# Performance work log

Measured on AMD Instinct MI355X. Metric: run time of the kernel, lower is better.

## Reference

```python
"""Hybrid bidirectional encoder trunk: DEPTH layers of parallel head groups.

Each layer: h = RMSNorm(x); one combined input projection h @ w_in is split into
three branches (bidirectional S5 state-space group, 2-D neighbourhood attention,
LongNet-style dilated sliding-window attention), each with its own SiLU gate path.
The gated branch outputs are concatenated over head groups and passed through a
single output projection, then added to the residual. A final RMSNorm follows.

Inputs:  x (BATCH, SEQ, D_MODEL) float32 plus per-layer parameters (leading DEPTH axis)
         and one T5 relative-position bias table shared by all layers.
Output:  (BATCH, SEQ, D_MODEL)
"""
import jax, jax.numpy as jnp
from jax import lax
import numpy as np

D_MODEL = 1024
BATCH = 4
SEQ = 4096
DEPTH = 2

HEAD_DIM = 64
W_SSM = 512
W_NA = 512
W_DIL = 512
MIX_WIDTH = W_SSM + W_NA + W_DIL
SSM_GROUP = 16
SSM_GROUPS = W_SSM // SSM_GROUP
SSM_STATE = 64
N_DIRS = 2
NA_HEADS = W_NA // HEAD_DIM
DIL_HEADS = W_DIL // HEAD_DIM
GRID_W = 64
NA_MAX_ROWS = 8
NA_COLS = 16
DIL_PATTERNS = ((128, 1), (512, 4), (2048, 16))
DIL_PAD = 1024
Q_BLOCK = 128
T5_BUCKETS = 32
T5_MAX_DIST = 1024
DT_MIN = 1e-3
DT_MAX = 1e-1
RMS_EPS = 1e-6
NEG_INF = -1e30
IN_COLS = 2 * W_SSM + 4 * W_NA + 4 * W_DIL
SPLIT_SIZES = (W_SSM, W_SSM, W_NA, W_NA, W_NA, W_NA, W_DIL, W_DIL, W_DIL, W_DIL)


def rmsnorm(x, g):
    xf = x.astype(jnp.float32)
    y = xf * lax.rsqrt(jnp.mean(xf * xf, axis=-1, keepdims=True) + RMS_EPS)
    return (y * g.astype(jnp.float32)).astype(x.dtype)


def _t5_bucket(rel):
    """T5 bidirectional relative-position bucket for static integer offsets (key - query)."""
    nb = T5_BUCKETS // 2
    max_exact = nb // 2
    n = np.abs(rel)
    large = max_exact + (np.log(np.maximum(n, 1) / max_exact) / np.log(T5_MAX_DIST / max_exact)
                         * (nb - max_exact)).astype(np.int32)
    large = np.minimum(large, nb - 1)
    return (np.where(rel > 0, nb, 0) + np.where(n < max_exact, n, large)).astype(np.int32)


def _ssm_combine(left, right):
    a_l, b_l = left
    a_r, b_r = right
    return a_r * a_l, a_r * b_l + b_r


def ssm_branch(xa, lam_re, lam_im, log_dt, b_re, b_im, c_re, c_im, d_skip, glu_w, glu_b):
    """Bidirectional S5: groups of 16 channels drive a 64-dim complex diagonal state (MIMO)."""
    f32 = jnp.float32
    bsz, s, _ = xa.shape
    u = xa.astype(f32).reshape(bsz, s, SSM_GROUPS, SSM_GROUP)
    y = d_skip.astype(f32).reshape(SSM_GROUPS, SSM_GROUP) * u
    for direction in range(N_DIRS):
        lam = lax.complex(lam_re[direction].astype(f32), lam_im[direction].astype(f32))
        dt = jnp.exp(log_dt[direction].astype(f32))[:, None]
        lam_bar = jnp.exp(lam * dt)
        b = lax.complex(b_re[direction].astype(f32), b_im[direction].astype(f32))
        b_bar = ((lam_bar - 1.0) / lam)[..., None] * b
        bu = jnp.einsum('gpc,bsgc->bsgp', b_bar, u)
        decay = jnp.broadcast_to(lam_bar, bu.shape)
        _, h = lax.associative_scan(_ssm_combine, (decay, bu), axis=1, reverse=(direction == 1))
        c = lax.complex(c_re[direction].astype(f32), c_im[direction].astype(f32))
        y = y + jnp.einsum('gcp,bsgp->bsgc', c, h).real
    y = y.reshape(bsz, s, W_SSM)
    g = jax.nn.gelu(y)
    out = g * jax.nn.sigmoid(g @ glu_w.astype(f32) + glu_b.astype(f32))
    return out.astype(xa.dtype)


def na_branch(q, k, v, rpb):
    """2-D neighbourhood attention over the (ROWS, GRID_W) token grid, window wr x NA_COLS."""
    bsz, s, _ = q.shape
    rows = s // GRID_W
    wr = min(NA_MAX_ROWS, rows)

    def heads(t):
        return t.reshape(bsz, rows, GRID_W, NA_HEADS, HEAD_DIM).transpose(0, 3, 1, 2, 4)

    q5 = heads(q) * (HEAD_DIM ** -0.5)
    k5 = heads(k)
    v5 = heads(v)
    j = np.arange(GRID_W)
    col_start = np.clip(j - NA_COLS // 2, 0, GRID_W - NA_COLS)
    col_idx = col_start[:, None] + np.arange(NA_COLS)[None, :]
    col_rel = col_idx - j[:, None] + (NA_COLS - 1)
    rpb_cols = rpb[:, :, col_rel]

    def row_fn(r):
        rs = jnp.clip(r - wr // 2, 0, rows - wr)
        qr = lax.dynamic_index_in_dim(q5, r, axis=2, keepdims=False)
        kr = lax.dynamic_slice_in_dim(k5, rs, wr, axis=2)[:, :, :, col_idx]
        vr = lax.dynamic_slice_in_dim(v5, rs, wr, axis=2)[:, :, :, col_idx]
        row_rel = rs + jnp.arange(wr) - r + (NA_MAX_ROWS - 1)
        bias = jnp.take(rpb_cols, row_rel, axis=1).transpose(0, 2, 1, 3)
        logits = jnp.einsum('bhjd,bhrjcd->bhjrc', qr, kr).astype(jnp.float32) + bias.astype(jnp.float32)
        p = jax.nn.softmax(logits.reshape(bsz, NA_HEADS, GRID_W, wr * NA_COLS), axis=-1)
        p = p.reshape(logits.shape).astype(v.dtype)
        return jnp.einsum('bhjrc,bhrjcd->bhjd', p, vr)

    out = lax.map(row_fn, jnp.arange(rows))
    return out.transpose(1, 0, 3, 2, 4).reshape(bsz, s, W_NA)


def dilated_branch(q, k, v, t5_bias):
    """Centred dilated sliding-window attention, patterns merged by softmax denominators."""
    bsz, s, _ = q.shape

    def heads(t):
        return t.reshape(bsz, s, DIL_HEADS, HEAD_DIM).transpose(0, 2, 1, 3)

    pad = ((0, 0), (0, 0), (DIL_PAD, DIL_PAD), (0, 0))
    qh = heads(q) * (HEAD_DIM ** -0.5)
    kp = jnp.pad(heads(k), pad)
    vp = jnp.pad(heads(v), pad)
    qi = np.arange(Q_BLOCK)
    patterns = []
    for w, d in DIL_PATTERNS:
        half = (w // 2) // d
        steps = np.arange(-half, half + 1)
        rel = d * steps
        bias = t5_bias[_t5_bucket(rel)].T
        idx = qi[:, None] + d * (steps + half)[None, :]
        patterns.append((d, half, rel, idx, bias))

    def block_fn(s0):
        qb = lax.dynamic_slice_in_dim(qh, s0, Q_BLOCK, axis=2)
        lses, outs = [], []
        for d, half, rel, idx, bias in patterns:
            seg_len = Q_BLOCK + 2 * half * d
            start = s0 + DIL_PAD - half * d
            kg = lax.dynamic_slice_in_dim(kp, start, seg_len, axis=2)[:, :, idx]
            vg = lax.dynamic_slice_in_dim(vp, start, seg_len, axis=2)[:, :, idx]
            logits = jnp.einsum('bhqd,bhqkd->bhqk', qb, kg).astype(jnp.float32) + bias[:, None, :].astype(jnp.float32)
            pos = s0 + qi[:, None] + rel[None, :]
            logits = jnp.where((pos >= 0) & (pos < s), logits, NEG_INF)
            m = jnp.max(logits, axis=-1, keepdims=True)
            p = jnp.exp(logits - m)
            den = jnp.sum(p, axis=-1, keepdims=True)
            outs.append(jnp.einsum('bhqk,bhqkd->bhqd', p, vg.astype(jnp.float32)) / den)
            lses.append(m + jnp.log(den))
        wts = jax.nn.softmax(jnp.stack(lses), axis=0)
        return jnp.sum(wts * jnp.stack(outs), axis=0).astype(q.dtype)

    out = lax.map(block_fn, jnp.arange(s // Q_BLOCK) * Q_BLOCK)
    return out.transpose(1, 0, 3, 2, 4).reshape(bsz, s, W_DIL)


def setup_inputs(seed: int = 0) -> dict:
    key = jax.random.key(seed)
    ks = jax.random.split(key, 20)
    f32 = jnp.float32
    G, P, C = SSM_GROUPS, SSM_STATE, SSM_GROUP
    nrm = lambda k, shape, sc: jax.random.normal(k, shape, f32) * sc
    lam_im_base = jnp.pi * jnp.arange(P, dtype=f32)
    return {
        "x": nrm(ks[0], (BATCH, SEQ, D_MODEL), 1.0),
        "norm_g": 1.0 + nrm(ks[1], (DEPTH, D_MODEL), 0.02),
        "w_in": nrm(ks[2], (DEPTH, D_MODEL, IN_COLS), D_MODEL ** -0.5),
        "w_out": nrm(ks[3], (DEPTH, MIX_WIDTH, D_MODEL), MIX_WIDTH ** -0.5),
        "ssm_lam_re": -0.5 + nrm(ks[4], (DEPTH, N_DIRS, G, P), 0.01),
        "ssm_lam_im": lam_im_base + nrm(ks[5], (DEPTH, N_DIRS, G, P), 0.01),
        "ssm_log_dt": jax.random.uniform(ks[6], (DEPTH, N_DIRS, G), f32, np.log(DT_MIN), np.log(DT_MAX)),
        "ssm_b_re": nrm(ks[7], (DEPTH, N_DIRS, G, P, C), (2 * C) ** -0.5),
        "ssm_b_im": nrm(ks[8], (DEPTH, N_DIRS, G, P, C), (2 * C) ** -0.5),
        "ssm_c_re": nrm(ks[9], (DEPTH, N_DIRS, G, C, P), P ** -0.5),
        "ssm_c_im": nrm(ks[10], (DEPTH, N_DIRS, G, C, P), P ** -0.5),
        "ssm_d": nrm(ks[11], (DEPTH, W_SSM), 1.0),
        "glu_w": nrm(ks[12], (DEPTH, W_SSM, W_SSM), W_SSM ** -0.5),
        "glu_b": nrm(ks[13], (DEPTH, W_SSM), 0.01),
        "na_rpb": nrm(ks[14], (DEPTH, NA_HEADS, 2 * NA_MAX_ROWS - 1, 2 * NA_COLS - 1), 0.1),
        "t5_bias": nrm(ks[15], (T5_BUCKETS, DIL_HEADS), 0.1),
        "final_g": 1.0 + nrm(ks[16], (D_MODEL,), 0.02),
    }


def reference(x, norm_g, w_in, w_out, ssm_lam_re, ssm_lam_im, ssm_log_dt, ssm_b_re, ssm_b_im,
              ssm_c_re, ssm_c_im, ssm_d, glu_w, glu_b, na_rpb, t5_bias, final_g):
    split_points = [int(v) for v in np.cumsum(SPLIT_SIZES)[:-1]]
    for l in range(DEPTH):
        h = rmsnorm(x, norm_g[l])
        proj = h @ w_in[l]
        xa, za, qb, kb, vb, zb, qc, kc, vc, zc = jnp.split(proj, split_points, axis=-1)
        ya = ssm_branch(xa, ssm_lam_re[l], ssm_lam_im[l], ssm_log_dt[l], ssm_b_re[l], ssm_b_im[l],
                        ssm_c_re[l], ssm_c_im[l], ssm_d[l], glu_w[l], glu_b[l]) * jax.nn.silu(za)
        yb = na_branch(qb, kb, vb, na_rpb[l]) * jax.nn.silu(zb)
        yc = dilated_branch(qc, kc, vc, t5_bias) * jax.nn.silu(zc)
        x = x + jnp.concatenate([ya, yb, yc], axis=-1) @ w_out[l]
    return rmsnorm(x, final_g)
```

## Files before the change

kernel.hip:

```cpp
#include <hip/hip_runtime.h>
#include <cstdio>
#include <cstdint>
#include <cmath>

typedef unsigned short bf16_t;

constexpr int NB = 4, SEQ = 4096, DM = 1024, NTOK = NB * SEQ, DEPTH = 2;
constexpr int IN_COLS = 5120, MIXW = 1536;
constexpr float RMS_EPS = 1e-6f;
constexpr int LCH = 16;
constexpr int NCHUNK = SEQ / LCH;
constexpr int NCHUNK_TOT = NB * NCHUNK;
constexpr int PLD = 4608;
constexpr int PC_ZA = 0, PC_QB = 512, PC_QC = 1024, PC_KB = 1536, PC_VB = 2048, PC_ZB = 2560, PC_KC = 3072, PC_VC = 3584, PC_ZC = 4096;
__host__ __device__ __forceinline__ int inproj_src_col(int n) {
    if (n < 512) return n;
    const int pc = n - 512, s = pc >> 9;
    const int seg = (s == 0) ? 1 : (s == 1) ? 2 : (s == 2) ? 6 : (s == 3) ? 3 : (s == 4) ? 4 : (s == 5) ? 5 : (s == 6) ? 7 : (s == 7) ? 8 : 9;
    return seg * 512 + (pc & 511);
}

constexpr size_t OFF_CTL = 0;
constexpr size_t OFF_SS = 1u << 20;
constexpr size_t OFF_PROJ = 2u << 20;
constexpr size_t SZ_PROJ = (size_t)NTOK * PLD * 2;
constexpr size_t OFF_XAG = OFF_PROJ + SZ_PROJ;
constexpr size_t SZ_XAG = (size_t)32 * NCHUNK_TOT * 512 * 2;
constexpr size_t OFF_XB = OFF_XAG + SZ_XAG;
constexpr size_t SZ_XB = (size_t)NTOK * DM * 2;
constexpr size_t OFF_G = OFF_XB + SZ_XB;
constexpr size_t SZ_G = (size_t)NTOK * 512 * 2;
constexpr size_t OFF_W = OFF_G + SZ_G;
constexpr size_t WS_NEED_NAIVE = OFF_W;

__host__ __device__ __forceinline__ unsigned f2bf(float f) { unsigned u = __builtin_bit_cast(unsigned, f); return (u + 0x7fffu + ((u >> 16) & 1u)) >> 16; }
__host__ __device__ __forceinline__ float bf2f(bf16_t b) { return __builtin_bit_cast(float, (unsigned)b << 16); }

__device__ __forceinline__ int hw_lane() { int r; asm volatile("v_mbcnt_lo_u32_b32 %0, -1, 0\n\tv_mbcnt_hi_u32_b32 %0, -1, %0" : "=v"(r)); return r; }
namespace pg8 {
#define PG8_LAS __attribute__((address_space(3)))
typedef short bf16x8 __attribute__((ext_vector_type(8)));
typedef float f32x4 __attribute__((ext_vector_type(4)));
typedef unsigned u32x4 __attribute__((ext_vector_type(4)));
typedef unsigned u32x2 __attribute__((ext_vector_type(2)));
constexpr int BM = 256, BK = 64, HALF = 128, HTB = HALF * BK * 2  , STAGE_BYTES = 8 * HTB, NXCD = 8, WGM = 8;

__host__ __device__ __forceinline__ int lds_byte(int r, int c) { const int st = (r >> 4) * 2 + (c >> 5), rr = r & 15, cc = c & 31, ob = rr * 64 + cc * 2; return st * 1024 + (ob ^ (((ob >> 9) & 1) << 5)); }
__host__ __device__ __forceinline__ void stage_rc(int b, int& R, int& C) { const int st = b / 1024, sb = b % 1024, swz = sb ^ (((sb >> 9) & 1) << 5); R = (st >> 1) * 16 + swz / 64; C = (st & 1) * 32 + (swz % 64) / 2; }
__host__ __device__ __forceinline__ int perm32(int rho) { const int n = rho >> 4, i = rho & 15; return 8 * (i >> 2) + 4 * n + (i & 3); }

struct Unit { int pm, pn, bz; };
struct Gemm { const bf16_t* A; const bf16_t* Bt; int lda, ldb, K; size_t a_bz, b_bz; };

struct StaticOrder {
    int nM, nN, nwg, G, c;
    __host__ __device__ void init(int M, int N, int G_, int c_) { nM = M / BM; nN = N / BM; nwg = nM * nN; G = G_; c = c_; }
    __host__ __device__ bool next(int i, Unit& u) const {
        const long L = (long)i * G + c; if (L >= nwg) return false;
        int wgid = (int)L; { const int q = nwg / NXCD, r = nwg % NXCD, xcd = wgid % NXCD, off = wgid / NXCD; wgid = (xcd < r ? xcd * (q + 1) : r * (q + 1) + (xcd - r) * q) + off; }
        const int nig = WGM * nN, gid = wgid / nig, fm = gid * WGM, gsz = (nM - fm) < WGM ? (nM - fm) : WGM;
        u.pm = fm + ((wgid % nig) % gsz); u.pn = (wgid % nig) / gsz; u.bz = 0; return true;
    }
};
struct BatchOrder {
    int nM, nwg, G, c;
    __host__ __device__ void init(int nM_, int nBatch, int G_, int c_) { nM = nM_; nwg = nM_ * nBatch; G = G_; c = c_; }
    __host__ __device__ bool next(int i, Unit& u) const {
        const long L = (long)i * G + c; if (L >= nwg) return false;
        u.bz = (int)L >> 2; u.pm = (int)L & 3; u.pn = 0; return true;
    }
};

struct OneUnit { Unit u; __host__ __device__ bool next(int i, Unit& o) const { if (i != 0) return false; o = u; return true; } };

__device__ __forceinline__ unsigned cvt_pk_bf16(float lo, float hi) { unsigned r; asm volatile("v_cvt_pk_bf16_f32 %0, %1, %2" : "=v"(r) : "v"(lo), "v"(hi)); return r; }
__device__ __forceinline__ u32x4 pack8(const f32x4 v0, const f32x4 v1) { u32x4 w; w.x = cvt_pk_bf16(v0[0], v0[1]); w.y = cvt_pk_bf16(v0[2], v0[3]); w.z = cvt_pk_bf16(v1[0], v1[1]); w.w = cvt_pk_bf16(v1[2], v1[3]); return w; }
__device__ __forceinline__ float bfl(unsigned w) { return __builtin_bit_cast(float, w << 16); }
__device__ __forceinline__ float bfh(unsigned w) { return __builtin_bit_cast(float, w & 0xffff0000u); }


struct EpiInProj {
    static constexpr bool PERM = true, AFTER_DRAIN = false;
    const float* sspart; bf16_t* proj; bf16_t* xag;
    __device__ __forceinline__ void operator()(const f32x4 (&acc)[2][2][4][2], const Unit& u, int wr, int wc, int fr, int fq) const {
        const int row0 = u.pm * BM + wr * 64 + fr, colt = u.pn * BM + wc * 32 + 8 * fq;
#pragma unroll
        for (int ai = 0; ai < 2; ++ai)
#pragma unroll
            for (int m = 0; m < 4; ++m) {
                const int row = row0 + ai * HALF + m * 16;
                const f32x4* sp = (const f32x4*)(sspart + (size_t)row * 16);
                const f32x4 s0 = sp[0], s1 = sp[1], s2 = sp[2], s3 = sp[3];
                const float ss = (((s0[0] + s0[1]) + (s0[2] + s0[3])) + ((s1[0] + s1[1]) + (s1[2] + s1[3]))) + (((s2[0] + s2[1]) + (s2[2] + s2[3])) + ((s3[0] + s3[1]) + (s3[2] + s3[3])));
                const float rinv = rsqrtf(ss * (1.0f / DM) + RMS_EPS);
#pragma unroll
                for (int bj = 0; bj < 2; ++bj) {
                    const int col = colt + bj * HALF;
                    const u32x4 w = pack8(acc[ai][bj][m][0] * rinv, acc[ai][bj][m][1] * rinv);
                    bf16_t* dst = (u.pn < 2) ? xag + ((size_t)(col >> 4) * NCHUNK_TOT + (row >> 4)) * 512 + (row & 15) * 16 + (col & 15)
                                             : proj + (size_t)row * PLD + (col - 512);
                    *(u32x4*)dst = w;
                }
                asm volatile("" ::: "memory");
            }
    }
};
struct EpiE {
    static constexpr bool PERM = true, AFTER_DRAIN = false;
    float* E;
    __device__ __forceinline__ void operator()(const f32x4 (&acc)[2][2][4][2], const Unit& u, int wr, int wc, int fr, int fq) const {
        const int row0 = u.pm * BM + wr * 64 + fr, colt = wc * 32 + 8 * fq;
#pragma unroll
        for (int ai = 0; ai < 2; ++ai)
#pragma unroll
            for (int m = 0; m < 4; ++m) {
                float* rp = E + ((size_t)u.bz * NCHUNK_TOT + row0 + ai * HALF + m * 16) * 256 + colt;
#pragma unroll
                for (int bj = 0; bj < 2; ++bj) { *(f32x4*)(rp + bj * HALF) = acc[ai][bj][m][0]; *(f32x4*)(rp + bj * HALF + 4) = acc[ai][bj][m][1]; }
                asm volatile("" ::: "memory");
            }
    }
};
struct EpiY {
    static constexpr bool PERM = true, AFTER_DRAIN = false;
    bf16_t* G;
    __device__ __forceinline__ static float gelu(float y) {
        const float a = 0.7978845608028654f * (y + 0.044715f * y * y * y);
        return y * __builtin_amdgcn_rcpf(1.0f + __builtin_amdgcn_exp2f(-2.885390081777927f * a));
    }
    __device__ __forceinline__ void operator()(const f32x4 (&acc)[2][2][4][2], const Unit& u, int wr, int wc, int fr, int fq) const {
        const int row0 = u.pm * BM + wr * 64 + fr, colt = wc * 32 + 8 * fq;
#pragma unroll
        for (int ai = 0; ai < 2; ++ai)
#pragma unroll
            for (int m = 0; m < 4; ++m) {
                const int n = row0 + ai * HALF + m * 16;
#pragma unroll
                for (int bj = 0; bj < 2; ++bj) {
                    const int col = colt + bj * HALF, t = col >> 4, c0 = col & 15;
                    f32x4 v0 = acc[ai][bj][m][0], v1 = acc[ai][bj][m][1];
#pragma unroll
                    for (int e = 0; e < 4; ++e) { v0[e] = gelu(v0[e]); v1[e] = gelu(v1[e]); }
                    *(u32x4*)(G + ((size_t)n * 16 + t) * 512 + u.bz * 16 + c0) = pack8(v0, v1);
                }
                asm volatile("" ::: "memory");
            }
    }
};
struct EpiGlu {
    static constexpr bool PERM = true, AFTER_DRAIN = false;
    const bf16_t* G; const float* bias; bf16_t* proj; int dry;
    __device__ __forceinline__ static float sig(float v) { return __builtin_amdgcn_rcpf(1.0f + __builtin_amdgcn_exp2f(-1.4426950408889634f * v)); }
    __device__ __forceinline__ void operator()(const f32x4 (&acc)[2][2][4][2], const Unit& u, int wr, int wc, int fr, int fq) const {
        const int row0 = u.pm * BM + wr * 64 + fr, colt = u.pn * BM + wc * 32 + 8 * fq;
#pragma unroll
        for (int bj = 0; bj < 2; ++bj) {
            const int col = colt + bj * HALF;
            const f32x4 b0 = *(const f32x4*)(bias + col), b1 = *(const f32x4*)(bias + col + 4);
#pragma unroll
            for (int ai = 0; ai < 2; ++ai)
#pragma unroll
                for (int m = 0; m < 4; ++m) {
                    const int row = row0 + ai * HALF + m * 16;
                    const u32x4 gg = *(const u32x4*)(G + (size_t)row * 512 + col);
                    bf16_t* zp = proj + (size_t)row * PLD + PC_ZA + col;
                    const u32x4 zz = *(const u32x4*)zp;
                    const f32x4 a0 = acc[ai][bj][m][0] + b0, a1 = acc[ai][bj][m][1] + b1;
                    f32x4 o0, o1;
#pragma unroll
                    for (int e = 0; e < 4; ++e) {
                        const unsigned gw0 = gg[e >> 1], zw0 = zz[e >> 1], gw1 = gg[2 + (e >> 1)], zw1 = zz[2 + (e >> 1)];
                        const float g0 = (e & 1) ? bfh(gw0) : bfl(gw0), z0 = (e & 1) ? bfh(zw0) : bfl(zw0);
                        const float g1 = (e & 1) ? bfh(gw1) : bfl(gw1), z1 = (e & 1) ? bfh(zw1) : bfl(zw1);
                        o0[e] = g0 * sig(a0[e]) * (z0 * sig(z0)); o1[e] = g1 * sig(a1[e]) * (z1 * sig(z1));
                    }
                    if (!dry) *(u32x4*)zp = pack8(o0, o1); else asm volatile("" :: "v"(o0), "v"(o1));
                    asm volatile("" ::: "memory");
                }
        }
    }
};
struct EpiOutProj {
    static constexpr bool PERM = true, AFTER_DRAIN = false;
    const float* xold; float* xout; bf16_t* xb; float* sspart; int write_xb; int dry;
    __device__ __forceinline__ void operator()(const f32x4 (&acc)[2][2][4][2], const Unit& u, int wr, int wc, int fr, int fq) const {
        const int row0 = u.pm * BM + wr * 64 + fr, colt = u.pn * BM + wc * 32 + 8 * fq;
#pragma unroll
        for (int ai = 0; ai < 2; ++ai)
#pragma unroll
            for (int m = 0; m < 4; ++m) {
                const int row = row0 + ai * HALF + m * 16;
                float ssl = 0.f;
#pragma unroll
                for (int bj = 0; bj < 2; ++bj) {
                    const size_t off = (size_t)row * DM + colt + bj * HALF;
                    const f32x4 n0 = *(const f32x4*)(xold + off) + acc[ai][bj][m][0], n1 = *(const f32x4*)(xold + off + 4) + acc[ai][bj][m][1];
                    if (!dry) { *(f32x4*)(xout + off) = n0; *(f32x4*)(xout + off + 4) = n1;
                    if (write_xb) *(u32x4*)(xb + off) = pack8(n0, n1); }
                    ssl += ((n0[0] * n0[0] + n0[1] * n0[1]) + (n0[2] * n0[2] + n0[3] * n0[3])) + ((n1[0] * n1[0] + n1[1] * n1[1]) + (n1[2] * n1[2] + n1[3] * n1[3]));
                }
                ssl += __shfl_xor(ssl, 16); ssl += __shfl_xor(ssl, 32);
                if (fq == 0 && !dry) sspart[(size_t)row * 16 + u.pn * 4 + wc] = ssl; else asm volatile("" :: "v"(ssl));
                asm volatile("" ::: "memory");
            }
    }
};

template <class Epi, class Sched, bool ALIGN_EPI = true>
__device__ __forceinline__ void gemm_phase(PG8_LAS unsigned char* lds, const Gemm g, const Sched& S, const Epi& E, int wave_s) {
    int tid = wave_s * 64 + hw_lane(); asm volatile("" : "+v"(tid));
    const int wid = __builtin_amdgcn_readfirstlane(tid >> 6), lane = tid & 63, wr = wid >> 2, wc = wid & 3, fr = lane & 15, fq = lane >> 4;
    int K = g.K; asm volatile("" : "+s"(K));
    const int nt = K / BK;
    unsigned voffA[2], voffB[2];
#pragma unroll
    for (int i = 0; i < 2; ++i) { int R, C; stage_rc(tid * 16 + i * 8192, R, C); const int Rb = Epi::PERM ? ((R & ~31) + perm32(R & 31)) : R;
        voffA[i] = (unsigned)(R * g.lda + C) * 2u; voffB[i] = (unsigned)(Rb * g.ldb + C) * 2u; }
    const size_t kstep = (size_t)(BK * 2);
    const size_t hstepA = (size_t)HALF * g.lda * 2, hstepB = (size_t)HALF * g.ldb * 2;
    const unsigned ldsw = (unsigned)wid * 1024u;
    const int aoff = lds_byte(wr * 64 + fr, fq * 8), boff = lds_byte(wc * 32 + fr, fq * 8);
#define PG8_SA(b, h) (((b) * 2 + (h)) * HTB)
#define PG8_SB(b, h) ((4 + (b) * 2 + (h)) * HTB)
#define PG8_STAGE(bufoff, gbase, voff) do { _Pragma("unroll") for (int _i = 0; _i < 2; ++_i) \
        __builtin_amdgcn_global_load_lds((const unsigned*)((const char*)(gbase) + (voff)[_i]), (PG8_LAS unsigned*)(lds + (bufoff) + ldsw + _i * 8192), 16, 0, 0); } while (0)
#define PG8_LDA(dst, b, h) do { _Pragma("unroll") for (int m = 0; m < 4; ++m) _Pragma("unroll") for (int k = 0; k < 2; ++k) dst[m][k] = *(const PG8_LAS bf16x8*)(lds + PG8_SA(b, h) + aoff + m * 2048 + k * 1024); } while (0)
#define PG8_LDB(dst, b, h) do { _Pragma("unroll") for (int n = 0; n < 2; ++n) _Pragma("unroll") for (int k = 0; k < 2; ++k) dst[n][k] = *(const PG8_LAS bf16x8*)(lds + PG8_SB(b, h) + boff + n * 2048 + k * 1024); } while (0)
#define PG8_MMA(ai, bj, At, Bt) do { __builtin_amdgcn_s_setprio(1); _Pragma("unroll") for (int m = 0; m < 4; ++m) _Pragma("unroll") for (int n = 0; n < 2; ++n) _Pragma("unroll") for (int k = 0; k < 2; ++k) \
        acc[ai][bj][m][n] = __builtin_amdgcn_mfma_f32_16x16x32_bf16(Bt[n][k], At[m][k], acc[ai][bj][m][n], 0, 0, 0); __builtin_amdgcn_s_setprio(0); } while (0)
#define PG8_WAIT_V(n) asm volatile("s_waitcnt vmcnt(" #n ")" ::: "memory")
#define PG8_WAIT_L(n) asm volatile("s_waitcnt lgkmcnt(" #n ")" ::: "memory")
#define PG8_BAR __builtin_amdgcn_s_barrier()
#define PG8_SCHED __builtin_amdgcn_sched_barrier(0)
#define PG8_ABASE(u) ((const char*)g.A + ((size_t)(u).bz * g.a_bz + (size_t)(u).pm * BM * g.lda) * 2)
#define PG8_BBASE(u) ((const char*)g.Bt + ((size_t)(u).bz * g.b_bz + (size_t)(u).pn * BM * g.ldb) * 2)
    Unit cur, nxt; int ui = 0;
    if (!S.next(0, cur)) return;
    f32x4 acc[2][2][4][2];
#pragma unroll
    for (int a = 0; a < 2; ++a)
#pragma unroll
        for (int b = 0; b < 2; ++b)
#pragma unroll
            for (int m = 0; m < 4; ++m)
#pragma unroll
                for (int n = 0; n < 2; ++n) acc[a][b][m][n] = (f32x4){0.f, 0.f, 0.f, 0.f};
    bf16x8 At[4][2], B0[2][2], B1[2][2];
    const char* cA = PG8_ABASE(cur); const char* cB = PG8_BBASE(cur);
    PG8_STAGE(PG8_SB(0, 0), cB, voffB); PG8_STAGE(PG8_SB(0, 1), cB + hstepB, voffB); PG8_STAGE(PG8_SA(0, 0), cA, voffA); PG8_STAGE(PG8_SA(0, 1), cA + hstepA, voffA);
    if (wr == 1) PG8_BAR;
    PG8_WAIT_V(2); PG8_BAR;
    PG8_STAGE(PG8_SB(1, 0), cB + kstep, voffB); PG8_STAGE(PG8_SA(1, 0), cA + kstep, voffA); PG8_STAGE(PG8_SB(1, 1), cB + hstepB + kstep, voffB);
    PG8_WAIT_V(6); PG8_BAR;
    for (;;) {
        const bool has_next = S.next(ui + 1, nxt);
        const char* nA = has_next ? PG8_ABASE(nxt) : cA; const char* nB = has_next ? PG8_BBASE(nxt) : cB;
        for (int t = 0; t < nt; t += 2) {
            const bool last = (t == nt - 2);
            const char* a1 = cA + (size_t)(t + 1) * kstep;
            const char* a2 = last ? nA : cA + (size_t)(t + 2) * kstep; const char* b2 = last ? nB : cB + (size_t)(t + 2) * kstep;
            const char* a3 = a2 + kstep; const char* b3 = b2 + kstep;
            PG8_LDB(B0, 0, 0); PG8_LDB(B1, 0, 1); PG8_SCHED; PG8_LDA(At, 0, 0); PG8_STAGE(PG8_SA(1, 1), a1 + hstepA, voffA);
            PG8_WAIT_V(8); PG8_WAIT_L(0); PG8_BAR; PG8_MMA(0, 0, At, B0); PG8_MMA(0, 1, At, B1); PG8_BAR; PG8_SCHED;
            PG8_LDA(At, 0, 1); PG8_STAGE(PG8_SB(0, 0), b2, voffB); PG8_STAGE(PG8_SB(0, 1), b2 + hstepB, voffB); PG8_STAGE(PG8_SA(0, 0), a2, voffA);
            PG8_WAIT_V(8); PG8_WAIT_L(0); PG8_BAR; PG8_MMA(1, 0, At, B0); PG8_MMA(1, 1, At, B1); PG8_BAR; PG8_SCHED;
            PG8_LDB(B0, 1, 0); PG8_LDB(B1, 1, 1); PG8_SCHED; PG8_LDA(At, 1, 0); PG8_STAGE(PG8_SA(0, 1), a2 + hstepA, voffA);
            PG8_WAIT_V(8); PG8_WAIT_L(0); PG8_BAR; PG8_MMA(0, 0, At, B0); PG8_MMA(0, 1, At, B1); PG8_BAR; PG8_SCHED;
            PG8_LDA(At, 1, 1); PG8_STAGE(PG8_SB(1, 0), b3, voffB); PG8_STAGE(PG8_SB(1, 1), b3 + hstepB, voffB); PG8_STAGE(PG8_SA(1, 0), a3, voffA);
            PG8_WAIT_V(8); PG8_WAIT_L(0); PG8_BAR; PG8_MMA(1, 0, At, B0); PG8_MMA(1, 1, At, B1); PG8_BAR; PG8_SCHED;
        }
        if constexpr (ALIGN_EPI) { if (wr == 0) PG8_BAR; }
        E(acc, cur, wr, wc, fr, fq);
        if (!has_next) break;
#pragma unroll
        for (int a = 0; a < 2; ++a)
#pragma unroll
            for (int b = 0; b < 2; ++b)
#pragma unroll
                for (int m = 0; m < 4; ++m)
#pragma unroll
                    for (int n = 0; n < 2; ++n) acc[a][b][m][n] = (f32x4){0.f, 0.f, 0.f, 0.f};
        cur = nxt; cA = nA; cB = nB; ++ui;
        if constexpr (ALIGN_EPI) { if (wr == 1) PG8_BAR; }
    }
    PG8_WAIT_V(0);
    if constexpr (!ALIGN_EPI) { if (wr == 0) PG8_BAR; }
    PG8_BAR;
#undef PG8_SA
#undef PG8_SB
#undef PG8_STAGE
#undef PG8_LDA
#undef PG8_LDB
#undef PG8_MMA
#undef PG8_WAIT_V
#undef PG8_WAIT_L
#undef PG8_BAR
#undef PG8_SCHED
#undef PG8_ABASE
#undef PG8_BBASE
}
}
namespace att {
#define LAS __attribute__((address_space(3)))
typedef short bf16x8 __attribute__((ext_vector_type(8)));
typedef short s16x4 __attribute__((ext_vector_type(4)));
typedef float f32x4 __attribute__((ext_vector_type(4)));
typedef unsigned u32x4 __attribute__((ext_vector_type(4)));
typedef unsigned u32x2 __attribute__((ext_vector_type(2)));
typedef float f32x2_t __attribute__((ext_vector_type(2)));
typedef __bf16 bf16x2_t __attribute__((ext_vector_type(2)));
constexpr int VROW = 160;
constexpr int VTILE = 32 * VROW;
constexpr int WAVE_LDS = 2 * VTILE;
constexpr float C2 = 0.125f * 1.4426950408889634f;
constexpr float NEG = -1e30f, MFLOOR = -1e20f, THR = 8.0f;
constexpr int TBW = 640, TBOFF = 240;
constexpr int T5TB_F = 8 * 3 * TBW, T5S_F = 8 * 4 * TBW, RPBS_F = 2 * 4 * 8 * 15 * 64;

__device__ __forceinline__ unsigned cvtpk(float lo, float hi) { f32x2_t v = {lo, hi}; bf16x2_t b = __builtin_convertvector(v, bf16x2_t); return __builtin_bit_cast(unsigned, b); }
__device__ __forceinline__ s16x4 vtr(LAS const char* p) { typedef short v4i16_t __attribute__((ext_vector_type(4))); return __builtin_bit_cast(s16x4, __builtin_amdgcn_ds_read_tr16_b64_v4i16((LAS v4i16_t*)p)); }

__device__ __forceinline__ float max3f(float a, float b, float c) { float r; asm("v_max3_f32 %0, %1, %2, %3" : "=v"(r) : "v"(a), "v"(b), "v"(c)); return r; }
__device__ __forceinline__ float max2f(float a, float b) { float r; asm("v_max_f32_e32 %0, %1, %2" : "=v"(r) : "v"(a), "v"(b)); return r; }
struct State { float m, l; f32x4 acc[4]; };
struct Stage { bf16x8 k00, k01, k10, k11; u32x4 v0, v1, v2, v3; };
struct Bias { f32x4 b0, b1; };

__device__ __forceinline__ void softmax_pv(State& st, f32x4 t0, f32x4 t1, LAS const char* vt, int lane) {
    const float mloc = max2f(max3f(max3f(t0[0], t0[1], t0[2]), t0[3], t1[0]), max3f(t1[1], t1[2], t1[3]));
    if (__builtin_amdgcn_ballot_w64(mloc > st.m + THR) != 0ull) {
        float mx = max2f(mloc, __shfl_xor(mloc, 16)); mx = max2f(mx, __shfl_xor(mx, 32));
        const float mn = max2f(st.m, mx);
        const float alpha = __builtin_amdgcn_exp2f(st.m - mn);
        st.m = mn; st.l *= alpha;
#pragma unroll
        for (int mt = 0; mt < 4; ++mt) st.acc[mt] = st.acc[mt] * alpha;
    }
    const float mn = st.m;
    f32x4 p0, p1;
#pragma unroll
    for (int e = 0; e < 4; ++e) { p0[e] = __builtin_amdgcn_exp2f(t0[e] - mn); p1[e] = __builtin_amdgcn_exp2f(t1[e] - mn); }
    st.l += (((p0[0] + p0[1]) + (p0[2] + p0[3])) + ((p1[0] + p1[1]) + (p1[2] + p1[3])));
    u32x4 pw; pw.x = cvtpk(p0[0], p0[1]); pw.y = cvtpk(p0[2], p0[3]); pw.z = cvtpk(p1[0], p1[1]); pw.w = cvtpk(p1[2], p1[3]);
    const bf16x8 pb = __builtin_bit_cast(bf16x8, pw);
    const int g = lane >> 4, qq = (lane & 15) >> 2, pp = lane & 3;
    LAS const char* vb = vt + (4 * g + qq) * VROW + pp * 8;
#pragma unroll
    for (int mt = 0; mt < 4; ++mt) {
        const s16x4 lo = vtr(vb + mt * 32), hi = vtr(vb + 16 * VROW + mt * 32);
        const bf16x8 av = (bf16x8){lo[0], lo[1], lo[2], lo[3], hi[0], hi[1], hi[2], hi[3]};
        st.acc[mt] = __builtin_amdgcn_mfma_f32_16x16x32_bf16(av, pb, st.acc[mt], 0, 0, 0);
    }
}
__device__ __forceinline__ void write_v(const Stage& s, LAS char* vt, int lane) {
    LAS char* vw = vt + (lane >> 1) * VROW + (lane & 1) * 64;
    *(LAS u32x4*)vw = s.v0; *(LAS u32x4*)(vw + 16) = s.v1; *(LAS u32x4*)(vw + 32) = s.v2; *(LAS u32x4*)(vw + 48) = s.v3;
}
__device__ __forceinline__ void qk(const Stage& s, const Bias& bs, bf16x8 bq0, bf16x8 bq1, f32x4& t0, f32x4& t1) {
    f32x4 s0 = (f32x4){0.f, 0.f, 0.f, 0.f}, s1 = s0;
    s0 = __builtin_amdgcn_mfma_f32_16x16x32_bf16(s.k00, bq0, s0, 0, 0, 0); s0 = __builtin_amdgcn_mfma_f32_16x16x32_bf16(s.k01, bq1, s0, 0, 0, 0);
    s1 = __builtin_amdgcn_mfma_f32_16x16x32_bf16(s.k10, bq0, s1, 0, 0, 0); s1 = __builtin_amdgcn_mfma_f32_16x16x32_bf16(s.k11, bq1, s1, 0, 0, 0);
    t0 = s0 * C2 + bs.b0; t1 = s1 * C2 + bs.b1;
}

__device__ __forceinline__ void finish(State& st, bf16_t* outp  , const bf16_t* zp, int lane) {
    float l = st.l; l += __shfl_xor(l, 16); l += __shfl_xor(l, 32);
    const float rl = 1.0f / l;
    const int g = lane >> 4;
#pragma unroll
    for (int mt = 0; mt < 4; ++mt) {
        const u32x2 zz = *(const u32x2*)(zp + mt * 16 + 4 * g);
        float o[4];
#pragma unroll
        for (int e = 0; e < 4; ++e) {
            const unsigned zw = zz[e >> 1]; const float z = (e & 1) ? __builtin_bit_cast(float, zw & 0xffff0000u) : __builtin_bit_cast(float, zw << 16);
            const float sz = z * __builtin_amdgcn_rcpf(1.0f + __builtin_amdgcn_exp2f(-1.4426950408889634f * z));
            o[e] = st.acc[mt][e] * rl * sz;
        }
        u32x2 w; w.x = cvtpk(o[0], o[1]); w.y = cvtpk(o[2], o[3]);
        *(u32x2*)(outp + mt * 16 + 4 * g) = w;
    }
}

template <int V = 0>
__device__ __forceinline__ void dil_task(bf16_t* proj, const float* tbl, int task, LAS char* vbuf, int lane, bf16_t* dry = nullptr) {
    const int r = task & 15, qb = (task >> 4) & 15, h = (task >> 8) & 7, b = task >> 11;
    const int q = lane & 15, g = lane >> 4;
    const int qr = qb * 256 + r;
    bf16_t* pb_ = proj + (size_t)b * SEQ * PLD;
    const bf16_t* qp = pb_ + (size_t)(qr + 16 * q) * PLD + PC_QC + h * 64 + g * 8;
    const bf16x8 bq0 = *(const bf16x8*)qp, bq1 = *(const bf16x8*)(qp + 32);
    const char* kbase = (const char*)(pb_ + PC_KC + h * 64);
    const char* vbase = (const char*)(pb_ + PC_VC + h * 64);
    const unsigned klane = (unsigned)g * 16u, vlane = (unsigned)(lane & 1) * 64u;
    const int sv = lane >> 1;
    State st; st.m = MFLOOR; st.l = 0.f;
#pragma unroll
    for (int mt = 0; mt < 4; ++mt) st.acc[mt] = (f32x4){0.f, 0.f, 0.f, 0.f};
    const float* tb0 = tbl + T5TB_F + ((size_t)h * 4 + (q & 3)) * TBW + TBOFF + 4 * g - (q & ~3);
    const float* tb1 = tbl + ((size_t)h * 3 + 1) * TBW + TBOFF + 4 * g - 4 * q;
    const float* tb2 = tbl + ((size_t)h * 3 + 2) * TBW + TBOFF + 4 * g - 16 * q;

#define DIL_PARAMS(ks, d, pat, ul0) const int pat = ((ks) >= 5) + ((ks) >= 11), d = 16 >> (2 * pat), ul0 = ((ks) - (5 * pat + (pat >> 1))) * 32;
    auto issue = [&](int ks, Stage& s) {
        if (V == 1 && ks > 2) return;
        DIL_PARAMS(ks, d, pat, ul0);
        const int pbase = qr + d * (ul0 - 64);
        int p0 = pbase + d * q, p1 = p0 + 16 * d, pv = pbase + d * sv;
        p0 = p0 < 0 ? 0 : (p0 > SEQ - 1 ? SEQ - 1 : p0); p1 = p1 < 0 ? 0 : (p1 > SEQ - 1 ? SEQ - 1 : p1); pv = pv < 0 ? 0 : (pv > SEQ - 1 ? SEQ - 1 : pv);
        const char* ka = kbase + ((unsigned)p0 * (unsigned)(PLD * 2) + klane); const char* kb = kbase + ((unsigned)p1 * (unsigned)(PLD * 2) + klane);
        const char* va = vbase + ((unsigned)pv * (unsigned)(PLD * 2) + vlane);
        if (V != 4 && V != 5) { s.k00 = *(const bf16x8*)ka; s.k01 = *(const bf16x8*)(ka + 64); s.k10 = *(const bf16x8*)kb; s.k11 = *(const bf16x8*)(kb + 64); }
        if (V != 3 && V != 5) { s.v0 = *(const u32x4*)va; s.v1 = *(const u32x4*)(va + 16); s.v2 = *(const u32x4*)(va + 32); s.v3 = *(const u32x4*)(va + 48); }
    };
    auto issue_b = [&](int ks, Bias& bs) {
        if (V == 1 && ks > 1) return;
        if (V == 3 || V == 4) return;
        DIL_PARAMS(ks, d, pat, ul0); (void)d;
        const float* tp = (pat == 0 ? tb0 : (pat == 1 ? tb1 : tb2)) + ul0;
        bs.b0 = *(const f32x4*)tp; bs.b1 = *(const f32x4*)(tp + 16);
    };
    auto compute = [&](int ks, const Stage& s, const Bias& bs) {
        if (V == 3) { asm volatile("" :: "v"(s.k00), "v"(s.k01), "v"(s.k10), "v"(s.k11)); return; }
        if (V == 4) { asm volatile("" :: "v"(s.v0), "v"(s.v1), "v"(s.v2), "v"(s.v3)); return; }
        if (V == 5) { asm volatile("" :: "v"(bs.b0), "v"(bs.b1)); return; }
        if (V == 2) { asm volatile("" :: "v"(s.k00), "v"(s.k01), "v"(s.k10), "v"(s.k11), "v"(s.v0), "v"(s.v1), "v"(s.v2), "v"(s.v3), "v"(bs.b0), "v"(bs.b1)); return; }
        LAS char* vt = vbuf + (ks & 1) * VTILE;
        write_v(s, vt, lane);
        f32x4 t0, t1; qk(s, bs, bq0, bq1, t0, t1);
        {
            DIL_PARAMS(ks, d, pat, ul0); (void)pat;
            const int pbase = qr + d * (ul0 - 64);
            if (pbase < 0 || pbase + 31 * d > SEQ - 1) {
                const int pk = pbase + d * 4 * g;
#pragma unroll
                for (int x = 0; x < 4; ++x) { if ((unsigned)(pk + d * x) >= (unsigned)SEQ) t0[x] = NEG; if ((unsigned)(pk + d * (16 + x)) >= (unsigned)SEQ) t1[x] = NEG; }
            }
        }
        softmax_pv(st, t0, t1, vt, lane);
    };
    Stage A, B, C, D;
    Bias X, Y;
    issue(0, A); issue(1, B); issue(2, C); issue_b(0, X);
#pragma unroll 1
    for (int ks = 0; ks < 20; ks += 4) {
        issue(ks + 3, D); issue_b(ks + 1, Y); compute(ks, A, X);
        issue(ks + 4, A); issue_b(ks + 2, X); compute(ks + 1, B, Y);
        issue(ks + 5, B); issue_b(ks + 3, Y); compute(ks + 2, C, X);
        issue(ks + 6, C); issue_b(ks + 4, X); compute(ks + 3, D, Y);
    }
    issue_b(21, Y); compute(20, A, X); issue_b(22, X); compute(21, B, Y); compute(22, C, X);
#undef DIL_PARAMS
    bf16_t* outp = dry ? dry + ((size_t)task * 16 + q) * 64 : pb_ + (size_t)(qr + 16 * q) * PLD + PC_QC + h * 64;
    finish(st, outp, pb_ + (size_t)(qr + 16 * q) * PLD + PC_ZC + h * 64, lane);
}

__device__ __forceinline__ void na_task(bf16_t* proj, const float* rpbs, int task, LAS char* vbuf, int lane, bf16_t* dry = nullptr) {
    const int jt = task & 3, r = (task >> 2) & 63, h = (task >> 8) & 7, b = task >> 11;
    const int q = lane & 15, g = lane >> 4;
    const int j0 = 16 * jt, j = j0 + q;
    int w0 = j0 - 8; w0 = w0 < 0 ? 0 : (w0 > 32 ? 32 : w0);
    int rs = r - 4; rs = rs < 0 ? 0 : (rs > 56 ? 56 : rs);
    int cs = j - 8; cs = cs < 0 ? 0 : (cs > 48 ? 48 : cs);
    bf16_t* pb_ = proj + (size_t)b * SEQ * PLD;
    const size_t tq = (size_t)(r * 64 + j);
    const bf16_t* qp = pb_ + tq * PLD + PC_QB + h * 64 + g * 8;
    const bf16x8 bq0 = *(const bf16x8*)qp, bq1 = *(const bf16x8*)(qp + 32);
    const char* kbase = (const char*)(pb_ + (size_t)(rs * 64 + w0) * PLD + PC_KB + h * 64);
    const char* vbase = (const char*)(pb_ + (size_t)(rs * 64 + w0) * PLD + PC_VB + h * 64);
    const int sv = lane >> 1;
    const unsigned koff = (unsigned)q * (unsigned)(PLD * 2) + (unsigned)g * 16u, voff = (unsigned)sv * (unsigned)(PLD * 2) + (unsigned)(lane & 1) * 64u;
    const int col = w0 - j + 32, c4 = col & 3;
    const float* tb = rpbs + (((size_t)c4 * 8 + h) * 15 + (rs - r + 7)) * 64 + (col - c4) + 4 * g;
    State st; st.m = MFLOOR; st.l = 0.f;
#pragma unroll
    for (int mt = 0; mt < 4; ++mt) st.acc[mt] = (f32x4){0.f, 0.f, 0.f, 0.f};
    const int kc0 = w0 + 4 * g - cs;
    auto issue = [&](int ks, Stage& s) {
        const char* ka = kbase + (size_t)ks * (64 * PLD * 2) + koff; const char* kb = ka + 16 * PLD * 2; const char* va = vbase + (size_t)ks * (64 * PLD * 2) + voff;
        s.k00 = *(const bf16x8*)ka; s.k01 = *(const bf16x8*)(ka + 64); s.k10 = *(const bf16x8*)kb; s.k11 = *(const bf16x8*)(kb + 64);
        s.v0 = *(const u32x4*)va; s.v1 = *(const u32x4*)(va + 16); s.v2 = *(const u32x4*)(va + 32); s.v3 = *(const u32x4*)(va + 48);
    };
    auto issue_b = [&](int ks, Bias& bs) { const float* tp = tb + ks * 64; bs.b0 = *(const f32x4*)tp; bs.b1 = *(const f32x4*)(tp + 16); };
    auto compute = [&](int ks, const Stage& s, const Bias& bs) {
        LAS char* vt = vbuf + (ks & 1) * VTILE;
        write_v(s, vt, lane);
        f32x4 t0, t1; qk(s, bs, bq0, bq1, t0, t1);
#pragma unroll
        for (int x = 0; x < 4; ++x) { if ((unsigned)(kc0 + x) >= 16u) t0[x] = NEG; if ((unsigned)(kc0 + 16 + x) >= 16u) t1[x] = NEG; }
        softmax_pv(st, t0, t1, vt, lane);
    };
    Stage A, B, C, D;
    Bias X, Y;
    issue(0, A); issue(1, B); issue(2, C); issue_b(0, X);
    issue(3, D); issue_b(1, Y); compute(0, A, X);
    issue(4, A); issue_b(2, X); compute(1, B, Y);
    issue(5, B); issue_b(3, Y); compute(2, C, X);
    issue(6, C); issue_b(4, X); compute(3, D, Y);
    issue(7, D); issue_b(5, Y); compute(4, A, X);
    issue_b(6, X); compute(5, B, Y); issue_b(7, Y); compute(6, C, X); compute(7, D, Y);
    finish(st, dry ? dry + ((size_t)task * 16 + q) * 64 : pb_ + tq * PLD + PC_QB + h * 64, pb_ + tq * PLD + PC_ZB + h * 64, lane);
}

constexpr int NA_IMG = 480 * 128;
__device__ __forceinline__ int fK(int kidx) { return (kidx >> 1) & 7; }
__device__ __forceinline__ int fV(int kidx) { return ((kidx >> 1) & 3) * 2; }
constexpr int DIL_IMG = 400 * 128;
struct QF { bf16x8 q0, q1; };
struct LdsBases { LAS const char* ka; LAS const char* kb; LAS const char* v[4]; };
__device__ __forceinline__ LdsBases lds_bases(LAS const char* Kimg, LAS const char* Vimg, int k0  , int v0k  , int lane) {
    const int g = lane >> 4, pp = lane & 3, ch = pp >> 1; LdsBases b;
    b.ka = Kimg + k0 * 128 + ((g ^ fK(k0)) * 16); b.kb = Kimg + k0 * 128 + (((4 + g) ^ fK(k0)) * 16);
    const int f0 = fV(v0k);
#pragma unroll
    for (int mt = 0; mt < 4; ++mt) b.v[mt] = Vimg + v0k * 128 + (pp & 1) * 8 + (((mt * 2 + ch) ^ f0) * 16);
    return b;
}
template <class MF>
__device__ __forceinline__ void lds_step(State& st, const QF& qf, const LdsBases& B, int so, const Bias& bs, MF maskfn) {
    const bf16x8 a00 = *(LAS const bf16x8*)(B.ka + so), a01 = *(LAS const bf16x8*)(B.kb + so);
    const bf16x8 a10 = *(LAS const bf16x8*)(B.ka + so + 2048), a11 = *(LAS const bf16x8*)(B.kb + so + 2048);
    f32x4 s0 = (f32x4){0.f, 0.f, 0.f, 0.f}, s1 = s0;
    s0 = __builtin_amdgcn_mfma_f32_16x16x32_bf16(a00, qf.q0, s0, 0, 0, 0); s0 = __builtin_amdgcn_mfma_f32_16x16x32_bf16(a01, qf.q1, s0, 0, 0, 0);
    s1 = __builtin_amdgcn_mfma_f32_16x16x32_bf16(a10, qf.q0, s1, 0, 0, 0); s1 = __builtin_amdgcn_mfma_f32_16x16x32_bf16(a11, qf.q1, s1, 0, 0, 0);
    f32x4 t0 = s0 * C2 + bs.b0, t1 = s1 * C2 + bs.b1;
    maskfn(t0, t1);
    const float mloc = max2f(max3f(max3f(t0[0], t0[1], t0[2]), t0[3], t1[0]), max3f(t1[1], t1[2], t1[3]));
    if (__builtin_amdgcn_ballot_w64(mloc > st.m + THR) != 0ull) {
        float mx = max2f(mloc, __shfl_xor(mloc, 16)); mx = max2f(mx, __shfl_xor(mx, 32));
        const float mn = max2f(st.m, mx); const float alpha = __builtin_amdgcn_exp2f(st.m - mn);
        st.m = mn; st.l *= alpha;
#pragma unroll
        for (int mt = 0; mt < 4; ++mt) st.acc[mt] = st.acc[mt] * alpha;
    }
    const float mn = st.m; f32x4 p0, p1;
#pragma unroll
    for (int e = 0; e < 4; ++e) { p0[e] = __builtin_amdgcn_exp2f(t0[e] - mn); p1[e] = __builtin_amdgcn_exp2f(t1[e] - mn); }
    st.l += (((p0[0] + p0[1]) + (p0[2] + p0[3])) + ((p1[0] + p1[1]) + (p1[2] + p1[3])));
    u32x4 pw; pw.x = cvtpk(p0[0], p0[1]); pw.y = cvtpk(p0[2], p0[3]); pw.z = cvtpk(p1[0], p1[1]); pw.w = cvtpk(p1[2], p1[3]);
    const bf16x8 pb = __builtin_bit_cast(bf16x8, pw);
#pragma unroll
    for (int mt = 0; mt < 4; ++mt) {
        const s16x4 lo = vtr(B.v[mt] + so), hi = vtr(B.v[mt] + so + 2048);
        const bf16x8 av = (bf16x8){lo[0], lo[1], lo[2], lo[3], hi[0], hi[1], hi[2], hi[3]};
        st.acc[mt] = __builtin_amdgcn_mfma_f32_16x16x32_bf16(av, pb, st.acc[mt], 0, 0, 0);
    }
}
__device__ __forceinline__ void na_block_task(bf16_t* proj, const float* rpbs, int bt, LAS char* lds, int wave, bf16_t* dry) {
    int lane = hw_lane();
    const int jt = bt & 3, rb = (bt >> 2) & 7, h = (bt >> 5) & 7, b = bt >> 8;
    const int r0 = 8 * rb, j0 = 16 * jt;
    int w0 = j0 - 8; w0 = w0 < 0 ? 0 : (w0 > 32 ? 32 : w0);
    int Rb = r0 - 4; Rb = Rb < 0 ? 0 : Rb;
    int Re = r0 + 3; Re = Re > 56 ? 56 : Re; Re += 8;
    const int nins = (Re - Rb) * 4;
    bf16_t* pb_ = proj + (size_t)b * SEQ * PLD;
    LAS char* Kimg = lds; LAS char* Vimg = lds + NA_IMG;
    {
        const int kl = lane >> 3, c = lane & 7;
        for (int ii = wave; ii < nins; ii += 8) {
            const int key = 8 * ii + kl, rl = key >> 5, col = key & 31;
            const bf16_t* row = pb_ + (size_t)((Rb + rl) * 64 + w0 + col) * PLD + h * 64;
            __builtin_amdgcn_global_load_lds((const unsigned*)(row + PC_KB + ((c ^ fK(key)) * 8)), (LAS unsigned*)(Kimg + ii * 1024), 16, 0, 0);
            __builtin_amdgcn_global_load_lds((const unsigned*)(row + PC_VB + ((c ^ fV(key)) * 8)), (LAS unsigned*)(Vimg + ii * 1024), 16, 0, 0);
        }
    }
    const int q = lane & 15, g = lane >> 4, qq = q >> 2, pp = lane & 3;
    const int r = r0 + wave, j = j0 + q;
    int rs = r - 4; rs = rs < 0 ? 0 : (rs > 56 ? 56 : rs);
    int cs = j - 8; cs = cs < 0 ? 0 : (cs > 48 ? 48 : cs);
    const size_t tq = (size_t)(r * 64 + j);
    const bf16_t* qp = pb_ + tq * PLD + PC_QB + h * 64 + g * 8;
    const bf16x8 bq0 = *(const bf16x8*)qp, bq1 = *(const bf16x8*)(qp + 32);
    const int col = w0 - j + 32, c4 = col & 3;
    const float* tb = rpbs + (((size_t)c4 * 8 + h) * 15 + (rs - r + 7)) * 64 + (col - c4) + 4 * g;
    const int kc0 = w0 + 4 * g - cs;
    State st; st.m = MFLOOR; st.l = 0.f;
#pragma unroll
    for (int mt = 0; mt < 4; ++mt) st.acc[mt] = (f32x4){0.f, 0.f, 0.f, 0.f};
    Bias bs; bs.b0 = *(const f32x4*)tb; bs.b1 = *(const f32x4*)(tb + 16);
    __syncthreads();
    const int kbase = (rs - Rb) * 32;
    const LdsBases Bn = lds_bases(Kimg, Vimg, kbase + q, kbase + 4 * g + qq, lane);
    QF qf; qf.q0 = bq0; qf.q1 = bq1;
    auto mk = [=](f32x4& t0, f32x4& t1) {
#pragma unroll
        for (int x = 0; x < 4; ++x) { if ((unsigned)(kc0 + x) >= 16u) t0[x] = NEG; if ((unsigned)(kc0 + 16 + x) >= 16u) t1[x] = NEG; } };
#pragma unroll 2
    for (int ks = 0; ks < 8; ++ks) {
        Bias nb = bs; if (ks + 1 < 8) { const float* tp = tb + (ks + 1) * 64; nb.b0 = *(const f32x4*)tp; nb.b1 = *(const f32x4*)(tp + 16); }
        lds_step(st, qf, Bn, ks * 4096, bs, mk);
        bs = nb;
    }
    finish(st, dry ? dry + (((size_t)bt * 8 + wave) * 16 + q) * 64 : pb_ + tq * PLD + PC_QB + h * 64, pb_ + tq * PLD + PC_ZB + h * 64, lane);
    __syncthreads();
}

template <class PF>
__device__ __forceinline__ void stage_keys(bf16_t* pb_, int h, int kcol, int vcol, int nkeys, PF posfn, LAS char* Kimg, LAS char* Vimg, int lane, int wave) {
    const int kl = lane >> 3, c = lane & 7;
    for (int ii = wave; ii < nkeys / 8; ii += 8) {
        const int key = 8 * ii + kl; int pos = posfn(key); pos = pos < 0 ? 0 : (pos > SEQ - 1 ? SEQ - 1 : pos);
        const bf16_t* row = pb_ + (size_t)pos * PLD + h * 64;
        __builtin_amdgcn_global_load_lds((const unsigned*)(row + kcol + ((c ^ fK(key)) * 8)), (LAS unsigned*)(Kimg + ii * 1024), 16, 0, 0);
        __builtin_amdgcn_global_load_lds((const unsigned*)(row + vcol + ((c ^ fV(key)) * 8)), (LAS unsigned*)(Vimg + ii * 1024), 16, 0, 0);
    }
}
template <int VAR = 0>
__device__ __forceinline__ void dil_block_task(bf16_t* proj, const float* tbl, int bt, LAS char* lds, int wave, bf16_t* dry) {
    int lane = hw_lane();
    const int qb = bt & 15, h = (bt >> 4) & 7, b = bt >> 7;
    const int q = lane & 15, g = lane >> 4, qq = q >> 2;
    const int q0 = qb * 256;
    const int ra = 4 * (wave >> 1) + (wave & 1), rb = ra + 2;
    bf16_t* pb_ = proj + (size_t)b * SEQ * PLD;
    LAS char* Kimg = lds; LAS char* Vimg = lds + DIL_IMG;
    if (VAR != 4) stage_keys(pb_, h, PC_KC, PC_VC, 400, [&](int k) { return q0 - 64 + k; }, Kimg, Vimg, lane, wave);
    QF qa, qbf;
    { const bf16_t* qp = pb_ + (size_t)(q0 + ra + 16 * q) * PLD + PC_QC + h * 64 + g * 8; qa.q0 = *(const bf16x8*)qp; qa.q1 = *(const bf16x8*)(qp + 32);
      qp += 2 * PLD; qbf.q0 = *(const bf16x8*)qp; qbf.q1 = *(const bf16x8*)(qp + 32); }
    State sa, sb; sa.m = MFLOOR; sa.l = 0.f; sb.m = MFLOOR; sb.l = 0.f;
#pragma unroll
    for (int mt = 0; mt < 4; ++mt) { sa.acc[mt] = (f32x4){0.f, 0.f, 0.f, 0.f}; sb.acc[mt] = (f32x4){0.f, 0.f, 0.f, 0.f}; }
    const unsigned to2 = (unsigned)((h * 3 + 2) * TBW + TBOFF + 4 * g - 16 * q);
    __syncthreads();
    {
        const bool needm = (q0 - 64 < 0) || (q0 + 15 + 383 - 64 > SEQ - 1);
        const LdsBases Ba = lds_bases(Kimg, Vimg, ra + q, ra + 4 * g + qq, lane), Bb = lds_bases(Kimg, Vimg, rb + q, rb + 4 * g + qq, lane);
#pragma unroll 2
        for (int ks = 0; ks < (VAR == 3 ? 0 : 12); ++ks) {
            Bias bs; bs.b0 = *(const f32x4*)(tbl + (to2 + (unsigned)(ks * 32))); bs.b1 = *(const f32x4*)(tbl + (to2 + (unsigned)(ks * 32 + 16)));
            const int u0 = ks * 32;
            auto mk = [&](int pk) { return [=](f32x4& t0, f32x4& t1) { if (needm) {
#pragma unroll
                for (int x = 0; x < 4; ++x) { if ((unsigned)(pk + x) >= (unsigned)SEQ) t0[x] = NEG; if ((unsigned)(pk + 16 + x) >= (unsigned)SEQ) t1[x] = NEG; } } }; };
            lds_step(sa, qa, Ba, ks * 4096, bs, mk(q0 + ra + u0 - 64 + 4 * g));
            lds_step(sb, qbf, Bb, ks * 4096, bs, mk(q0 + rb + u0 - 64 + 4 * g));
        }
    }
    __syncthreads();
    asm volatile("" : "+v"(lane));
#pragma unroll 1
    for (int t = 0; t < (VAR == 2 ? 0 : 2); ++t) {
        const int q = lane & 15, g = lane >> 4, qq = q >> 2;
        const unsigned to1 = (unsigned)((h * 3 + 1) * TBW + TBOFF + 4 * g - 4 * q);
        const int c0 = 2 * t;
        if (VAR != 4) stage_keys(pb_, h, PC_KC, PC_VC, 392, [&](int k) { const int cl = k >= 196 ? 1 : 0; return q0 - 256 + c0 + cl + 4 * (k - 196 * cl); }, Kimg, Vimg, lane, wave);
        const int r = t == 0 ? ra : rb, cl = r & 1, kb = cl * 196 + (r >> 2);
        const bool needm = (q0 - 256 < 0) || (q0 + 15 + 4 * 127 > SEQ - 1);
        const LdsBases Bc = lds_bases(Kimg, Vimg, kb + q, kb + 4 * g + qq, lane);
        __syncthreads();
#pragma unroll 2
        for (int ks = 0; ks < 6; ++ks) {
            Bias bs; bs.b0 = *(const f32x4*)(tbl + (to1 + (unsigned)(ks * 32))); bs.b1 = *(const f32x4*)(tbl + (to1 + (unsigned)(ks * 32 + 16)));
            const int u0 = ks * 32;
            const int pk = q0 + r + 4 * (u0 - 64 + 4 * g);
            auto mk = [=](f32x4& t0, f32x4& t1) { if (needm) {
#pragma unroll
                for (int x = 0; x < 4; ++x) { if ((unsigned)(pk + 4 * x) >= (unsigned)SEQ) t0[x] = NEG; if ((unsigned)(pk + 4 * (16 + x)) >= (unsigned)SEQ) t1[x] = NEG; } } };
            if (t == 0) lds_step(sa, qa, Bc, ks * 4096, bs, mk);
            else        lds_step(sb, qbf, Bc, ks * 4096, bs, mk);
        }
        __syncthreads();
    }
    lane = hw_lane();
    {
    const int q = lane & 15, g = lane >> 4, qq = q >> 2;
    LAS char* wbuf = lds + wave * 16384;
    const char* kbase = (const char*)(pb_ + PC_KC + h * 64); const char* vbase = (const char*)(pb_ + PC_VC + h * 64);
    const int kl = lane >> 3, c = lane & 7;
    const unsigned to0 = (unsigned)(T5TB_F + (h * 4 + (q & 3)) * TBW + TBOFF + 4 * g - (q & ~3));
    struct RowStage { u32x4 k[4], v[4]; };
#pragma unroll 1
    for (int t = 0; t < (VAR == 1 ? 0 : 2); ++t) {
        const int qr = q0 + (t == 0 ? ra : rb);
        auto issue = [&](int ks, RowStage& s, Bias& bsn) {
            const int pbase = qr + 16 * (ks * 32 - 64);
#pragma unroll
            for (int i = 0; i < 4; ++i) { int pos = pbase + 16 * (8 * i + kl); pos = pos < 0 ? 0 : (pos > SEQ - 1 ? SEQ - 1 : pos);
                const unsigned off = (unsigned)pos * (unsigned)(PLD * 2) + (unsigned)c * 16u;
                s.k[i] = *(const u32x4*)(kbase + off); s.v[i] = *(const u32x4*)(vbase + off); }
            bsn.b0 = *(const f32x4*)(tbl + (to0 + (unsigned)(ks * 32))); bsn.b1 = *(const f32x4*)(tbl + (to0 + (unsigned)(ks * 32 + 16)));
        };
        auto compute = [&](int ks, const RowStage& s, const Bias& bsn, State& st, const QF& qf) {
            LAS char* Kw = wbuf + (ks & 1) * 8192; LAS char* Vw = Kw + 4096;
#pragma unroll
            for (int i = 0; i < 4; ++i) { const int key = 8 * i + kl;
                *(LAS u32x4*)(Kw + key * 128 + ((c ^ fK(key)) * 16)) = s.k[i]; *(LAS u32x4*)(Vw + key * 128 + ((c ^ fV(key)) * 16)) = s.v[i]; }
            const LdsBases Bw = lds_bases(Kw, Vw, q, 4 * g + qq, lane);
            const int pbase = qr + 16 * (ks * 32 - 64); const bool needm = pbase < 0 || pbase + 31 * 16 > SEQ - 1; const int pk = pbase + 64 * g;
            lds_step(st, qf, Bw, 0, bsn, [=](f32x4& t0, f32x4& t1) { if (needm) {
#pragma unroll
                for (int x = 0; x < 4; ++x) { if ((unsigned)(pk + 16 * x) >= (unsigned)SEQ) t0[x] = NEG; if ((unsigned)(pk + 16 * (16 + x)) >= (unsigned)SEQ) t1[x] = NEG; } } });
        };
        RowStage A, B; Bias X, Y;
        issue(0, A, X); issue(1, B, Y);
        compute(0, A, X, sa, qa); issue(2, A, X); compute(1, B, Y, sa, qa); issue(3, B, Y); compute(2, A, X, sa, qa); issue(4, A, X); compute(3, B, Y, sa, qa); compute(4, A, X, sa, qa);
        { const State ts = sa; sa = sb; sb = ts; const QF tq = qa; qa = qbf; qbf = tq; }
    }
    }
    asm volatile("" : "+v"(lane));
    { const int q = lane & 15;
    finish(sa, dry ? dry + (((size_t)bt * 16 + ra) * 16 + q) * 64 : pb_ + (size_t)(q0 + ra + 16 * q) * PLD + PC_QC + h * 64, pb_ + (size_t)(q0 + ra + 16 * q) * PLD + PC_ZC + h * 64, lane);
    finish(sb, dry ? dry + (((size_t)bt * 16 + rb) * 16 + q) * 64 : pb_ + (size_t)(q0 + rb + 16 * q) * PLD + PC_QC + h * 64, pb_ + (size_t)(q0 + rb + 16 * q) * PLD + PC_ZC + h * 64, lane); }
    __syncthreads();
}
#undef LAS
}
constexpr int NWAVES = 8;
#define GAS __attribute__((address_space(1)))
#define LAS __attribute__((address_space(3)))
typedef unsigned v4u __attribute__((ext_vector_type(4)));
typedef float f32x4 __attribute__((ext_vector_type(4)));
typedef GAS unsigned gu32;
#define RLX_AGENT __ATOMIC_RELAXED, __HIP_MEMORY_SCOPE_AGENT

constexpr size_t SZ_WINT = (size_t)IN_COLS * DM * 2, SZ_WOUTT = (size_t)DM * MIXW * 2, SZ_GLUT = 512 * 512 * 2, SZ_TM = (size_t)32 * 256 * 512 * 2, SZ_MS = (size_t)32 * 256 * 256 * 2;
constexpr size_t OFF_WOUTT0 = OFF_W, OFF_WOUTT1 = OFF_WOUTT0 + SZ_WOUTT, OFF_WINT1 = OFF_WOUTT1 + SZ_WOUTT, OFF_GLUT1 = OFF_WINT1 + SZ_WINT, OFF_TM1 = OFF_GLUT1 + SZ_GLUT, OFF_MS1 = OFF_TM1 + SZ_TM;
constexpr size_t WS_NEED = OFF_MS1 + SZ_MS;
constexpr size_t DO_WINT0 = 0, DO_GLUT0 = DO_WINT0 + SZ_WINT, DO_TM0 = DO_GLUT0 + SZ_GLUT, DO_MS0 = DO_TM0 + SZ_TM;
static_assert(DO_MS0 + SZ_MS <= (size_t)NTOK * DM * 4, "layer-0 tables fit in d_out");
static_assert(WS_NEED <= (size_t)256 * 1024 * 1024, "workspace map fits 256 MiB");
constexpr size_t CTL_ZERO_BYTES = 262144;
constexpr int CW_BAR = 1024;
constexpr int CW_WORK = 256;
constexpr int CW_YDONE = 512;
constexpr size_t OFF_T5TB = 524288;
constexpr size_t OFF_RPBS = OFF_T5TB + (size_t)(att::T5TB_F + att::T5S_F) * 4;
static_assert(OFF_RPBS + (size_t)att::RPBS_F * 4 <= OFF_SS, "small tables fit in the control MiB");

constexpr int RING_BYTES = 131072;
constexpr int MISC_OFF = RING_BYTES;
constexpr int LDS_BYTES = 147456;
static_assert(NWAVES * att::WAVE_LDS <= RING_BYTES && 2 * att::NA_IMG <= RING_BYTES && 2 * att::DIL_IMG <= RING_BYTES, "attention LDS");

#define XB_TMO      128
#define XB_XCNT(j)  (256  + 64 * (j))
#define XB_XSUB(j)  (1280 + 64 * (j))
#define XB_XGEN(j)  (2304 + 64 * (j))
#define XB_TOP      3328
#define XB_TOPGEN   3392
#define XCD_BAR_WORDS 3456
#define XB_SPIN_CAP (1u << 18)
__device__ __forceinline__ unsigned xb_ld(unsigned* p)              { return __hip_atomic_load(p, __ATOMIC_RELAXED, __HIP_MEMORY_SCOPE_AGENT); }
__device__ __forceinline__ unsigned xb_add(unsigned* p, unsigned v) { return __hip_atomic_fetch_add(p, v, __ATOMIC_RELAXED, __HIP_MEMORY_SCOPE_AGENT); }
__device__ __forceinline__ unsigned xb_xcc_id() { return (unsigned)__builtin_amdgcn_s_getreg((3 << 11) | 20) & 0xFu; }
#define XB_SPIN(cond, bar) do { unsigned _sp = 0; while (cond) { __builtin_amdgcn_s_sleep(1); \
    if ((++_sp & 255u) == 0u) { if (xb_ld(&(bar)[XB_TMO])) break; if (_sp > XB_SPIN_CAP) { atomicAdd(&(bar)[XB_TMO], 1u); break; } } } } while (0)
struct XcdBarrier { unsigned* bar; unsigned x; volatile LAS unsigned* st; };
__device__ __forceinline__ XcdBarrier xcd_barrier_post(unsigned* bar, volatile LAS unsigned* st, int wave_s) {
    XcdBarrier b; b.bar = bar; b.x = xb_xcc_id(); b.st = st;
    if (wave_s == 0 && hw_lane() == 0) (void)xb_add(&bar[XB_XCNT(b.x)], 1u);
    return b;
}
__device__ __forceinline__ void xcd_barrier_complete(unsigned* bar, unsigned x, unsigned& nloc, unsigned& nx) {
    const unsigned G = gridDim.x * gridDim.y * gridDim.z;
    unsigned sum, cnt, mine, sp = 0u;
    for (;;) {
        sum = 0u; cnt = 0u; mine = 0u;
#pragma unroll
        for (unsigned j = 0; j < 16; ++j) { const unsigned c = xb_ld(&bar[XB_XCNT(j)]); sum += c; cnt += (c > 0u) ? 1u : 0u; mine = (j == x) ? c : mine; }
        if (sum == G) break;
        __builtin_amdgcn_s_sleep(1);
        if ((++sp & 255u) == 0u) { if (xb_ld(&bar[XB_TMO])) break; if (sp > XB_SPIN_CAP) { atomicAdd(&bar[XB_TMO], 1u); break; } }
    }
    nloc = mine > 0u ? mine : 1u; nx = cnt > 0u ? cnt : 1u;
}
__device__ __forceinline__ void xcd_barrier(const XcdBarrier& b, int wave_s) {
    asm volatile("s_waitcnt vmcnt(0)" ::: "memory");
    __syncthreads();
    if (wave_s == 0 && hw_lane() == 0) {
        unsigned* bar = b.bar;
        __builtin_amdgcn_s_waitcnt(0);
        unsigned nloc = b.st[0], nx = b.st[1];
        if (nloc == 0u) { xcd_barrier_complete(bar, b.x, nloc, nx); b.st[0] = nloc; b.st[1] = nx; }
        const unsigned old = xb_add(&bar[XB_XSUB(b.x)], 1u);
        const unsigned gen = old / nloc;
        if (old + 1u == (gen + 1u) * nloc) {
            __builtin_amdgcn_fence(__ATOMIC_RELEASE, "agent");
            asm volatile("s_waitcnt vmcnt(0)" ::: "memory");
            const unsigned og = xb_add(&bar[XB_TOP], 1u);
            const unsigned tg = og / nx;
            if (og + 1u == (tg + 1u) * nx) xb_add(&bar[XB_TOPGEN], 1u);
            else XB_SPIN(xb_ld(&bar[XB_TOPGEN]) == tg, bar);
            __builtin_amdgcn_fence(__ATOMIC_ACQUIRE, "agent");
            xb_add(&bar[XB_XGEN(b.x)], 1u);
            asm volatile("s_waitcnt vmcnt(0)" ::: "memory");
        } else {
            XB_SPIN(xb_ld(&bar[XB_XGEN(b.x)]) == gen, bar);
            __builtin_amdgcn_fence(__ATOMIC_ACQUIRE, "agent");
            asm volatile("s_waitcnt vmcnt(0)" ::: "memory");
        }
    }
    __syncthreads();
}

struct Args { const float* in[17]; float* out; unsigned char* ws; int ph_lo, ph_hi; int li, skip; };

__device__ __forceinline__ float wave_sum(float v) {
#pragma unroll
    for (int o = 1; o < 64; o <<= 1) v += __shfl_xor(v, o);
    return v;
}
__device__ __forceinline__ unsigned pk2(float lo, float hi) { return f2bf(lo) | (f2bf(hi) << 16); }

__device__ __forceinline__ void p0_transpose_item(const float* W, int K, int Nsrc, bf16_t* WT, int k0, int n0s, int n0d, const float* kscale, LAS float* scr, int lane) {
    float tv[32];
#pragma unroll
    for (int i = 0; i < 32; ++i) { const int kk = 2 * i + (lane >> 5); tv[i] = W[(size_t)(k0 + kk) * Nsrc + n0s + (lane & 31)]; }
    const float ksc = kscale ? kscale[k0 + lane] : 1.f;
#pragma unroll
    for (int i = 0; i < 32; ++i) { const int kk = 2 * i + (lane >> 5); scr[kk * 33 + (lane & 31)] = tv[i] * __shfl(ksc, kk); }
    asm volatile("s_waitcnt lgkmcnt(0)" ::: "memory");
    const int c = lane & 7;
#pragma unroll
    for (int j = 0; j < 4; ++j) { const int n = (lane >> 3) + 8 * j; const LAS float* s = scr + (8 * c) * 33 + n;
        v4u o; o.x = pk2(s[0 * 33], s[1 * 33]); o.y = pk2(s[2 * 33], s[3 * 33]); o.z = pk2(s[4 * 33], s[5 * 33]); o.w = pk2(s[6 * 33], s[7 * 33]);
        *(v4u*)(WT + (size_t)(n0d + n) * K + k0 + 8 * c) = o; }
    asm volatile("s_waitcnt lgkmcnt(0)" ::: "memory");
}
__device__ __forceinline__ void p0_xrow(const float* xrow, bf16_t* orow, float* ssrow, int lane) {
    const f32x4* xr = (const f32x4*)xrow + lane;
    f32x4 v[4]; float s = 0.f;
#pragma unroll
    for (int j = 0; j < 4; ++j) { v[j] = xr[64 * j]; s += (v[j].x * v[j].x + v[j].y * v[j].y) + (v[j].z * v[j].z + v[j].w * v[j].w); }
    s = wave_sum(s);
    unsigned long long* o8 = (unsigned long long*)orow + lane;
#pragma unroll
    for (int j = 0; j < 4; ++j) o8[64 * j] = (unsigned long long)pk2(v[j].x, v[j].y) | ((unsigned long long)pk2(v[j].z, v[j].w) << 32);
    if (lane < 16) ssrow[lane] = lane == 0 ? s : 0.f;
}
__device__ __forceinline__ int t5_bucket_dev(int rel) {
    const int n = rel < 0 ? -rel : rel;
    const int large = 8 + (n >= 15) + (n >= 27) + (n >= 50) + (n >= 91) + (n >= 166) + (n >= 305) + (n >= 559);
    return (rel > 0 ? 16 : 0) + (n < 8 ? n : large);
}
__device__ __forceinline__ void p0_ssm_tables(const Args& a, int l, int g, int d, bf16_t* TM, bf16_t* Ms, LAS float* scr, int wave_s) {
    int tid = wave_s * 64 + hw_lane(); asm volatile("" : "+v"(tid));
    LAS float* pw = scr;
    LAS float* fc = pw + 64 * 17 * 2;
    LAS float* Cc = fc + 2 * 64 * 2;
    LAS float* Bb = Cc + 2048;
    LAS float* C2 = Bb + 2048;
    LAS float* B2 = C2 + 2048;
    LAS float* Kt = B2 + 2048;
    const float* lam_re = a.in[4]; const float* lam_im = a.in[5]; const float* log_dt = a.in[6];
    const float* b_re = a.in[7]; const float* b_im = a.in[8]; const float* c_re = a.in[9]; const float* c_im = a.in[10]; const float* dskip = a.in[11];
    const int pg = (l * 2 + d) * 32 + g, pg2 = (l * 2 + (1 - d)) * 32 + g;
    if (tid < 128) {
        const int o = tid >> 6, p = tid & 63, pgx = o == 0 ? pg : pg2;
        const float lre = lam_re[pgx * 64 + p], lim = lam_im[pgx * 64 + p], dt = expf(log_dt[pgx]);
        const float er = expf(lre * dt), lbr = er * cosf(lim * dt), lbi = er * sinf(lim * dt);
        const float nr = lbr - 1.f, ni = lbi, den = lre * lre + lim * lim;
        fc[(o * 64 + p) * 2] = (nr * lre + ni * lim) / den; fc[(o * 64 + p) * 2 + 1] = (ni * lre - nr * lim) / den;
        if (o == 0) { float wr = 1.f, wi = 0.f;
            for (int k = 0; k <= 16; ++k) { pw[(p * 17 + k) * 2] = wr; pw[(p * 17 + k) * 2 + 1] = wi; const float t = wr * lbr - wi * lbi; wi = wr * lbi + wi * lbr; wr = t; } }
    }
    __syncthreads();
    for (int i = tid; i < 1024; i += NWAVES * 64) {
        Cc[i * 2] = c_re[(size_t)pg * 1024 + i]; Cc[i * 2 + 1] = c_im[(size_t)pg * 1024 + i];
        { const int p = i >> 4; const float br = b_re[(size_t)pg * 1024 + i], bi = b_im[(size_t)pg * 1024 + i], fr = fc[p * 2], fi = fc[p * 2 + 1];
          Bb[i * 2] = fr * br - fi * bi; Bb[i * 2 + 1] = fr * bi + fi * br; }
        if (d == 0) {
            C2[i * 2] = c_re[(size_t)pg2 * 1024 + i]; C2[i * 2 + 1] = c_im[(size_t)pg2 * 1024 + i];
            const int p = i >> 4; const float br = b_re[(size_t)pg2 * 1024 + i], bi = b_im[(size_t)pg2 * 1024 + i], fr = fc[(64 + p) * 2], fi = fc[(64 + p) * 2 + 1];
            B2[i * 2] = fr * br - fi * bi; B2[i * 2 + 1] = fr * bi + fi * br; }
    }
    __syncthreads();
    {
        const int kh = tid >> 8, c = (tid >> 4) & 15, cp = tid & 15;
        float Kk[8];
#pragma unroll
        for (int k = 0; k < 8; ++k) Kk[k] = 0.f;
        float k0o = 0.f;
#pragma unroll 2
        for (int p = 0; p < 64; ++p) {
            const float Cr = Cc[(c * 64 + p) * 2], Ci = Cc[(c * 64 + p) * 2 + 1], br = Bb[(p * 16 + cp) * 2], bi = Bb[(p * 16 + cp) * 2 + 1];
            const LAS float* pwp = pw + (p * 17 + kh * 8) * 2;
#pragma unroll
            for (int k = 0; k < 8; ++k) { const float pr = pwp[2 * k], pi = pwp[2 * k + 1]; const float wr = Cr * pr - Ci * pi, wi = Cr * pi + Ci * pr; Kk[k] += wr * br - wi * bi; }
            if (d == 0 && kh == 0) k0o += C2[(c * 64 + p) * 2] * B2[(p * 16 + cp) * 2] - C2[(c * 64 + p) * 2 + 1] * B2[(p * 16 + cp) * 2 + 1];
        }
#pragma unroll
        for (int k = 0; k < 8; ++k) Kt[(kh * 8 + k) * 256 + c * 16 + cp] = Kk[k];
        if (d == 0 && kh == 0) Kt[16 * 256 + c * 16 + cp] = k0o;
    }
    __syncthreads();
    for (int idx = tid; idx < 256 * 128; idx += NWAVES * 64) {
        const int row = idx >> 7, col = (idx & 127) * 2, t = row >> 4, cc = row & 15, s_ = col >> 4, c2 = col & 15;
        const int k = d == 0 ? t - s_ : s_ - t;
        if (k < 0 || (d == 1 && k == 0)) continue;
        float v0 = Kt[k * 256 + cc * 16 + c2], v1 = Kt[k * 256 + cc * 16 + c2 + 1];
        if (k == 0) { v0 += Kt[16 * 256 + cc * 16 + c2]; v1 += Kt[16 * 256 + cc * 16 + c2 + 1];
            const float dd = dskip[l * 512 + g * 16 + cc]; if (c2 == cc) v0 += dd; if (c2 + 1 == cc) v1 += dd; }
        *(unsigned*)(TM + (size_t)row * 512 + col) = pk2(v0, v1);
    }
    {
        const int p = tid & 63, cq = tid >> 6;
#pragma unroll
        for (int h2 = 0; h2 < 2; ++h2) { const int c = cq + 8 * h2; const float Cr = Cc[(c * 64 + p) * 2], Ci = Cc[(c * 64 + p) * 2 + 1];
#pragma unroll 4
            for (int e = 1; e <= 16; ++e) { const float pr = pw[(p * 17 + e) * 2], pi = pw[(p * 17 + e) * 2 + 1]; const float wr = Cr * pr - Ci * pi, wi = Cr * pi + Ci * pr;
                const int t = d == 0 ? e - 1 : 16 - e; bf16_t* rowp = TM + (size_t)(t * 16 + c) * 512 + 256 + d * 128 + p;
                rowp[0] = (bf16_t)f2bf(wr); rowp[64] = (bf16_t)f2bf(-wi); } }
    }
    {
        const int sc = tid & 255, e = sc >> 4, cp = sc & 15, ph = tid >> 8, s_ = d == 0 ? 15 - e : e;
#pragma unroll 4
        for (int it = 0; it < 32; ++it) { const int p = ph + 2 * it; const float pr = pw[(p * 17 + e) * 2], pi = pw[(p * 17 + e) * 2 + 1], br = Bb[(p * 16 + cp) * 2], bi = Bb[(p * 16 + cp) * 2 + 1];
            Ms[(size_t)(d * 128 + p) * 256 + s_ * 16 + cp] = (bf16_t)f2bf(pr * br - pi * bi); Ms[(size_t)(d * 128 + 64 + p) * 256 + s_ * 16 + cp] = (bf16_t)f2bf(pr * bi + pi * br); }
    }
    __syncthreads();
}

constexpr int N_PHASES = 8;
__global__ void __launch_bounds__(NWAVES * 64, 2) mega_fwd(Args args) {
    extern __shared__ __attribute__((aligned(16))) unsigned char lds_raw[];
    LAS unsigned char* lds = (LAS unsigned char*)lds_raw;
    volatile LAS unsigned* MISC = (volatile LAS unsigned*)(lds + MISC_OFF);
    const int wave_s = __builtin_amdgcn_readfirstlane((int)threadIdx.x >> 6);
#define PHASE_LANES int lane = hw_lane(); asm volatile("" : "+v"(lane)); const int wave = wave_s; const int ptid = wave * 64 + lane; (void)ptid;
    const int G = gridDim.x; int vcu; { const int bx = blockIdx.x; vcu = (G % 8 == 0) ? (bx % 8) * (G / 8) + bx / 8 : bx; }
    unsigned char* ws = args.ws; unsigned char* dout = (unsigned char*)args.out;
    unsigned* ctl = (unsigned*)(ws + OFF_CTL);
    if (wave_s == 0) { const int l0 = hw_lane(); if (l0 < 32) MISC[l0] = 0u; }
    __syncthreads();
    XcdBarrier bar = xcd_barrier_post(ctl + CW_BAR + args.li * XCD_BAR_WORDS, MISC + 8, wave_s);
    const int lo = args.ph_lo, hi = args.ph_hi;
#ifndef REP_P0
#define REP_P0 1
#endif
#ifndef REP_INPROJ
#define REP_INPROJ 1
#endif
#ifndef REP_EG
#define REP_EG 1
#endif
#ifndef DRY_NA
#define DRY_NA 0
#endif
#ifndef DRY_DIL
#define DRY_DIL 0
#endif
#ifndef REP_SCAN
#define REP_SCAN 1
#endif
#ifndef REP_Y
#define REP_Y 1
#endif
#ifndef DRYVAR
#define DRYVAR 0
#endif
#ifndef CT_SKIP
#define CT_SKIP 0
#endif
#ifndef PHASE_MASK
#define PHASE_MASK 0xff
#endif
#define INR(k) (lo <= (k) && (k) < hi)
#define IN(k) (((PHASE_MASK >> ((k) == 7 ? 4 : (k))) & 1) && INR(k))
#define INL(j) (((PHASE_MASK >> ((j) + 1)) & 1) && INR(pb + (j)))
#define SEAM(k) do { if (INR(k) && INR((k) + 1)) xcd_barrier(bar, wave_s); } while (0)

    bf16_t* proj = (bf16_t*)(ws + OFF_PROJ); bf16_t* xag = (bf16_t*)(ws + OFF_XAG); bf16_t* xb = (bf16_t*)(ws + OFF_XB); float* Ebuf = (float*)(ws + OFF_XB);
    bf16_t* Gb = (bf16_t*)(ws + OFF_G); float* sspart = (float*)(ws + OFF_SS);
    float* rpbs = (float*)(ws + OFF_RPBS); float* t5tb = (float*)(ws + OFF_T5TB);
    const int dry = (args.skip >> 8) & 1; bf16_t* dryp = dry ? Gb : nullptr;

    if (IN(0)) for (int rep_ = 0; rep_ < REP_P0; ++rep_) {
        PHASE_LANES
        const int NTB = 128;
        for (int ti = vcu; ti < NTB; ti += G) {
            const int l = ti >> 6, g = (ti >> 1) & 31, d = ti & 1;
            bf16_t* TM = (bf16_t*)(l == 0 ? dout + DO_TM0 : ws + OFF_TM1) + (size_t)g * 256 * 512;
            bf16_t* Ms = (bf16_t*)(l == 0 ? dout + DO_MS0 : ws + OFF_MS1) + (size_t)g * 256 * 256;
            p0_ssm_tables(args, l, g, d, TM, Ms, (LAS float*)lds, wave_s);
        }
        {
            const float* rpb = args.in[14]; const float* t5 = args.in[15];
            for (int i = vcu * NWAVES * 64 + ptid; i < att::RPBS_F; i += G * NWAVES * 64) {
                const int ii = i & 63, rr = (i >> 6) % 15, h = (i / (64 * 15)) & 7, c = (i / (64 * 15 * 8)) & 3, l = i / (64 * 15 * 8 * 4); const int cr = ii + c - 17;
                rpbs[i] = (ii + c < 64 && cr >= 0 && cr <= 30) ? rpb[(((size_t)l * 8 + h) * 15 + rr) * 31 + cr] * 1.4426950408889634f : 0.f; }
            for (int i = vcu * NWAVES * 64 + ptid; i < att::T5TB_F + att::T5S_F; i += G * NWAVES * 64) {
                int h, pat, idx;
                if (i < att::T5TB_F) { idx = i % att::TBW; pat = (i / att::TBW) % 3; h = i / (3 * att::TBW); }
                else { const int i2 = i - att::T5TB_F; const int c = (i2 / att::TBW) & 3; h = i2 / (4 * att::TBW); pat = 0; idx = i2 % att::TBW - c; }
                const int w = idx - att::TBOFF; const int d = pat == 0 ? 16 : (pat == 1 ? 4 : 1);
                t5tb[i] = (idx >= 0 && w >= 0 && w <= 128) ? t5[t5_bucket_dev(d * (w - 64)) * 8 + h] * 1.4426950408889634f : att::NEG; }
        }
        {
            LAS float* scr = (LAS float*)(lds + wave * 16384);
            constexpr int I_IN = (DM / 64) * (IN_COLS / 32), I_OUT = (MIXW / 64) * (DM / 32), I_GLU = (512 / 64) * (512 / 32), I_L = I_IN + I_OUT + I_GLU, I_TOT = 2 * I_L + NTOK;
            const int NW_ALL = G * NWAVES, gw = vcu * NWAVES + wave; const bool tblk = vcu < NTB && G > NTB;
            const int NW2 = tblk ? 0 : (G - NTB) * NWAVES, gw2 = (vcu - NTB) * NWAVES + wave;
            const int P1N = G > NTB ? 9 : (I_TOT + NW_ALL - 1) / NW_ALL, I_P1 = P1N * NW_ALL < I_TOT ? P1N * NW_ALL : I_TOT;
            for (int pass = 0; pass < 2; ++pass) {
                const int i0 = pass == 0 ? gw : I_P1 + gw2, i1 = pass == 0 ? I_P1 : I_TOT, st = pass == 0 ? NW_ALL : NW2;
                if (pass == 1 && NW2 == 0) break;
                for (int it = i0; it < i1; it += st) {
                    if (it >= 2 * I_L) { const int mrow = it - 2 * I_L; p0_xrow(args.in[0] + (size_t)mrow * DM, xb + (size_t)mrow * DM, sspart + (size_t)mrow * 16, lane); continue; }
                    const int l = it / I_L; int r = it % I_L;
                    if (r < I_IN) { const int nblk = IN_COLS / 32, kb = r / nblk, nb = r % nblk;
                        p0_transpose_item(args.in[2] + (size_t)l * DM * IN_COLS, DM, IN_COLS, (bf16_t*)(l == 0 ? dout + DO_WINT0 : ws + OFF_WINT1), 64 * kb, inproj_src_col(32 * nb), 32 * nb, args.in[1] + l * DM, scr, lane); continue; }
                    r -= I_IN;
                    if (r < I_OUT) { const int nblk = DM / 32, kb = r / nblk, nb = r % nblk;
                        p0_transpose_item(args.in[3] + (size_t)l * MIXW * DM, MIXW, DM, (bf16_t*)(ws + (l == 0 ? OFF_WOUTT0 : OFF_WOUTT1)), 64 * kb, 32 * nb, 32 * nb, nullptr, scr, lane); continue; }
                    r -= I_OUT;
                    { const int nblk = 512 / 32, kb = r / nblk, nb = r % nblk;
                        p0_transpose_item(args.in[12] + (size_t)l * 512 * 512, 512, 512, (bf16_t*)(l == 0 ? dout + DO_GLUT0 : ws + OFF_GLUT1), 64 * kb, 32 * nb, 32 * nb, nullptr, scr, lane); }
                }
            }
        }
    }
    SEAM(0);

    for (int l = 0; l < DEPTH; ++l) {
        const int pb = 1 + 3 * l;
        const bf16_t* WinT = (const bf16_t*)(l == 0 ? dout + DO_WINT0 : ws + OFF_WINT1);
        const bf16_t* WoutT = (const bf16_t*)(ws + (l == 0 ? OFF_WOUTT0 : OFF_WOUTT1));
        const bf16_t* GluT = (const bf16_t*)(l == 0 ? dout + DO_GLUT0 : ws + OFF_GLUT1);
        const bf16_t* TM = (const bf16_t*)(l == 0 ? dout + DO_TM0 : ws + OFF_TM1);
        const bf16_t* Ms = (const bf16_t*)(l == 0 ? dout + DO_MS0 : ws + OFF_MS1);
        if (INL(0)) for (int rep_ = 0; rep_ < REP_INPROJ; ++rep_) {
            pg8::Gemm gm{xb, WinT, DM, DM, DM, 0, 0}; pg8::StaticOrder S; S.init(NTOK, IN_COLS, G, (int)blockIdx.x);
            pg8::EpiInProj E{sspart, proj, xag};
            pg8::gemm_phase<pg8::EpiInProj, pg8::StaticOrder>(lds, gm, S, E, wave_s);
        }
        SEAM(pb + 0);
        if (INL(1)) {
            constexpr int NCHAIN = 128;
            if (!(args.skip & 1)) for (int cid = vcu; cid < NCHAIN; cid += G) {
                const int g = cid >> 2, b = cid & 3;
                { pg8::Gemm gm{xag, Ms, 512, 256, 256, (size_t)NCHUNK_TOT * 512, (size_t)256 * 256}; pg8::OneUnit S; S.u = pg8::Unit{b, 0, g};
                  pg8::EpiE E{Ebuf};
                  pg8::gemm_phase<pg8::EpiE, pg8::OneUnit>(lds, gm, S, E, wave_s); }
                asm volatile("s_waitcnt vmcnt(0)" ::: "memory"); __syncthreads();
                {
                    PHASE_LANES
                    const float* lam_re = args.in[4]; const float* lam_im = args.in[5]; const float* log_dt = args.in[6];
                    LAS float* sx = (LAS float*)lds;
#pragma unroll 1
                    for (int d = 0; d < 2; ++d) {
                        const int p = lane, pg = (l * 2 + d) * 32 + g;
                        const float lre = lam_re[pg * 64 + p], lim = lam_im[pg * 64 + p], dt = expf(log_dt[pg]);
                        const float er = expf(lre * dt); float ar = er * cosf(lim * dt), ai = er * sinf(lim * dt);
#pragma unroll
                        for (int i = 0; i < 4; ++i) { const float t = ar * ar - ai * ai; ai = 2.f * ar * ai; ar = t; }
                        const float* Ep = Ebuf + ((size_t)g * NCHUNK_TOT + b * NCHUNK) * 256 + d * 128 + p;
                        bf16_t* Cp = xag + ((size_t)g * NCHUNK_TOT + b * NCHUNK) * 512 + 256 + d * 128 + p;
                        float er_[32], ei_[32];
#pragma unroll
                        for (int i = 0; i < 32; ++i) { const int s = wave * 32 + i, k = d == 0 ? s : NCHUNK - 1 - s; er_[i] = Ep[(size_t)k * 256]; ei_[i] = Ep[(size_t)k * 256 + 64]; }
                        float cr = 0.f, ci = 0.f;
#pragma unroll
                        for (int i = 0; i < 32; ++i) { const float xr = er_[i], xi = ei_[i]; er_[i] = cr; ei_[i] = ci; const float t = ar * cr - ai * ci + xr; ci = ar * ci + ai * cr + xi; cr = t; }
                        sx[(wave * 64 + lane) * 2] = cr; sx[(wave * 64 + lane) * 2 + 1] = ci;
                        float a32r = ar, a32i = ai;
#pragma unroll
                        for (int i = 0; i < 5; ++i) { const float t = a32r * a32r - a32i * a32i; a32i = 2.f * a32r * a32i; a32r = t; }
                        __syncthreads();
                        float inr = 0.f, ini = 0.f;
                        for (int j = 0; j < wave; ++j) { const float tr = sx[(j * 64 + lane) * 2], ti = sx[(j * 64 + lane) * 2 + 1]; const float t = a32r * inr - a32i * ini + tr; ini = a32r * ini + a32i * inr + ti; inr = t; }
                        float pr = inr, pi = ini;
#pragma unroll
                        for (int i = 0; i < 32; ++i) { const int s = wave * 32 + i, k = d == 0 ? s : NCHUNK - 1 - s;
                            Cp[(size_t)k * 512] = (bf16_t)f2bf(er_[i] + pr); Cp[(size_t)k * 512 + 64] = (bf16_t)f2bf(ei_[i] + pi);
                            const float t = ar * pr - ai * pi; pi = ar * pi + ai * pr; pr = t; }
                        __syncthreads();
                    }
                }
                asm volatile("s_waitcnt vmcnt(0)" ::: "memory"); __syncthreads();
                { pg8::Gemm gm{xag, TM, 512, 512, 512, (size_t)NCHUNK_TOT * 512, (size_t)256 * 512}; pg8::OneUnit S; S.u = pg8::Unit{b, 0, g};
                  pg8::EpiY E{Gb};
                  pg8::gemm_phase<pg8::EpiY, pg8::OneUnit>(lds, gm, S, E, wave_s); }
                asm volatile("s_waitcnt vmcnt(0)" ::: "memory"); __syncthreads();
                if (wave_s == 0 && hw_lane() == 0) {
                    __builtin_amdgcn_fence(__ATOMIC_RELEASE, "agent"); asm volatile("s_waitcnt vmcnt(0)" ::: "memory");
                    __hip_atomic_fetch_add(ctl + CW_YDONE + (l * 4 + b) * 64, 1u, __ATOMIC_RELAXED, __HIP_MEMORY_SCOPE_AGENT);
                }
            }
            {
                const float* rp = rpbs + (size_t)l * 4 * 8 * 15 * 64;
                int nNA, naB, naS, nDI, diB, diS, nGL, glB, glS;
                if (G == 2 * NCHAIN) {
                    const int x = (vcu & (NCHAIN - 1)) >> 5, j = vcu & 31;
                    if (vcu < NCHAIN) { nNA = 7; naB = x * 224 + j; naS = 32; nDI = 1; diB = x * 32 + j; diS = 32; nGL = 0; glB = 0; glS = 1; }
                    else { nNA = 1; naB = 896 + x * 32 + j; naS = 32; nDI = 3; diB = NCHAIN + x * 96 + j; diS = 32; nGL = 1; glB = vcu - NCHAIN; glS = 1; }
                } else { nNA = (1024 - vcu + G - 1) / G; naB = vcu; naS = G; nDI = (512 - vcu + G - 1) / G; diB = vcu; diS = G; nGL = (128 - vcu + G - 1) / G; glB = vcu; glS = G; }
#pragma unroll 1
                for (int i = 0; i < ((args.skip & 2) ? 0 : nNA); ++i) att::na_block_task(proj, rp, naB + i * naS, (LAS char*)lds, wave_s, dryp);
#ifdef DILVAR
                if (dry) { for (int i = 0; i < ((args.skip & 4) ? 0 : nDI); ++i) att::dil_block_task<DILVAR>(proj, t5tb, diB + i * diS, (LAS char*)lds, wave_s, dryp); } else
#endif
#pragma unroll 1
                for (int i = 0; i < ((args.skip & 4) ? 0 : nDI); ++i) att::dil_block_task(proj, t5tb, diB + i * diS, (LAS char*)lds, wave_s, dryp);
#pragma unroll 1
                for (int i = 0; i < ((args.skip & 8) ? 0 : nGL); ++i) {
                    const int u = glB + i * glS, bq = u >> 5;
                    if (wave_s == 0) {
                        unsigned* cw = ctl + CW_YDONE + (l * 4 + bq) * 64; unsigned sp = 0;
                        while (__builtin_amdgcn_readfirstlane(__hip_atomic_load(cw, __ATOMIC_RELAXED, __HIP_MEMORY_SCOPE_AGENT)) < 32u) { __builtin_amdgcn_s_sleep(2); if (++sp > (1u << 22)) break; }
                        __builtin_amdgcn_fence(__ATOMIC_ACQUIRE, "agent"); asm volatile("s_waitcnt vmcnt(0)" ::: "memory");
                    }
                    __syncthreads();
                    pg8::Gemm gm{Gb, GluT, 512, 512, 512, 0, 0}; pg8::OneUnit S; S.u = pg8::Unit{u >> 1, u & 1, 0};
                    pg8::EpiGlu E{Gb, args.in[13] + l * 512, proj, dry};
                    pg8::gemm_phase<pg8::EpiGlu, pg8::OneUnit>(lds, gm, S, E, wave_s);
                    __syncthreads();
                }
            }
        }
        SEAM(pb + 1);
        if (INL(2)) {
            pg8::Gemm gm{proj, WoutT, PLD, MIXW, MIXW, 0, 0}; pg8::StaticOrder S; S.init(NTOK, DM, G, (int)blockIdx.x);
            pg8::EpiOutProj E{l == 0 ? args.in[0] : args.out, args.out, xb, sspart, l == 0 ? 1 : 0, dry};
            pg8::gemm_phase<pg8::EpiOutProj, pg8::StaticOrder>(lds, gm, S, E, wave_s);
        }
        SEAM(pb + 2);
    }
    if (IN(7)) {
        PHASE_LANES
        const float* fg = args.in[16];
        const int gw = vcu * NWAVES + wave, NGW = G * NWAVES;
        for (int m = gw; m < NTOK; m += NGW) {
            const f32x4* sp = (const f32x4*)(sspart + (size_t)m * 16);
            const f32x4 s0 = sp[0], s1 = sp[1], s2 = sp[2], s3 = sp[3];
            const float ss = (((s0[0] + s0[1]) + (s0[2] + s0[3])) + ((s1[0] + s1[1]) + (s1[2] + s1[3]))) + (((s2[0] + s2[1]) + (s2[2] + s2[3])) + ((s3[0] + s3[1]) + (s3[2] + s3[3])));
            const float rinv = rsqrtf(ss * (1.0f / DM) + RMS_EPS);
            f32x4* xr = (f32x4*)(args.out + (size_t)m * DM) + lane;
#pragma unroll
            for (int j = 0; j < 4; ++j) { const f32x4 gv = *((const f32x4*)fg + lane + 64 * j); const f32x4 ov = xr[64 * j] * rinv * gv; if (!dry) xr[64 * j] = ov; else asm volatile("" :: "v"(ov)); }
        }
    }
#undef IN
#undef INL
#undef INR
#undef SEAM
}
#ifndef EXTRA_PLAN
#define EXTRA_PLAN
#endif
#define HOST_PLAN launch_mega(d_in, d_out, d_ws, stream, 0, N_PHASES, 0, 0); EXTRA_PLAN
static int g_grid = 0;
static void launch_mega(void* const* d_in, void* d_out, void* d_ws, hipStream_t stream, int lo, int hi, int li, int skip) {
    Args a{};
    for (int i = 0; i < 17; ++i) a.in[i] = (const float*)d_in[i];
    a.out = (float*)d_out; a.ws = (unsigned char*)d_ws; a.ph_lo = lo; a.ph_hi = hi; a.li = li; a.skip = skip;
    hipLaunchKernelGGL(mega_fwd, dim3(g_grid), dim3(NWAVES * 64), LDS_BYTES, stream, a);
    const hipError_t le = hipPeekAtLastError();
    if (le != hipSuccess) fprintf(stderr, "kernel_launch: launch failed: %s (grid %d)\n", hipGetErrorName(le), g_grid);
}
extern "C" void kernel_launch(void* const* d_in, const int* in_sizes, int n_in, void* d_out, int out_size, void* d_ws, size_t ws_size, hipStream_t stream) {
    if (g_grid == 0) {
        if (n_in != 17 || in_sizes[0] != NTOK * DM || out_size != NTOK * DM || ws_size < WS_NEED) { fprintf(stderr, "kernel_launch: unexpected shapes (n_in %d in0 %d out %d ws %zu need %zu)\n", n_in, n_in > 0 ? in_sizes[0] : -1, out_size, ws_size, (size_t)WS_NEED); g_grid = -1; return; }
        int dev = 0, cus = 0, per_cu = 0;
        if (hipGetDevice(&dev) != hipSuccess || hipDeviceGetAttribute(&cus, hipDeviceAttributeMultiprocessorCount, dev) != hipSuccess) { g_grid = -1; return; }
        if (hipFuncSetAttribute((const void*)mega_fwd, hipFuncAttributeMaxDynamicSharedMemorySize, LDS_BYTES) != hipSuccess) { fprintf(stderr, "kernel_launch: hipFuncSetAttribute failed\n"); g_grid = -1; return; }
        if (hipOccupancyMaxActiveBlocksPerMultiprocessor(&per_cu, (const void*)mega_fwd, NWAVES * 64, LDS_BYTES) != hipSuccess || per_cu < 1) { fprintf(stderr, "kernel_launch: occupancy query says %d\n", per_cu); per_cu = 1; }
        (void)hipGetLastError();
        g_grid = cus * 1;
    }
    if (g_grid < 0) return;
    (void)hipMemsetAsync((char*)d_ws + OFF_CTL, 0, CTL_ZERO_BYTES, stream);
    HOST_PLAN
}
```

Baseline: 918.6 us.

## Batch epilogue loads, restructure attention softmax state, stage bias tables in LDS

```diff
diff --git a/kernel.hip b/kernel.hip
--- a/kernel.hip
+++ b/kernel.hip
@@ -85,12 +85,16 @@
     __device__ __forceinline__ void operator()(const f32x4 (&acc)[2][2][4][2], const Unit& u, int wr, int wc, int fr, int fq) const {
         const int row0 = u.pm * BM + wr * 64 + fr, colt = u.pn * BM + wc * 32 + 8 * fq;
 #pragma unroll
-        for (int ai = 0; ai < 2; ++ai)
+        for (int ai = 0; ai < 2; ++ai) {
+            f32x4 sp[4][4];
+#pragma unroll
+            for (int m = 0; m < 4; ++m) { const f32x4* p = (const f32x4*)(sspart + (size_t)(row0 + ai * HALF + m * 16) * 16);
+#pragma unroll
+                for (int j = 0; j < 4; ++j) sp[m][j] = p[j]; }
 #pragma unroll
             for (int m = 0; m < 4; ++m) {
                 const int row = row0 + ai * HALF + m * 16;
-                const f32x4* sp = (const f32x4*)(sspart + (size_t)row * 16);
-                const f32x4 s0 = sp[0], s1 = sp[1], s2 = sp[2], s3 = sp[3];
+                const f32x4 s0 = sp[m][0], s1 = sp[m][1], s2 = sp[m][2], s3 = sp[m][3];
                 const float ss = (((s0[0] + s0[1]) + (s0[2] + s0[3])) + ((s1[0] + s1[1]) + (s1[2] + s1[3]))) + (((s2[0] + s2[1]) + (s2[2] + s2[3])) + ((s3[0] + s3[1]) + (s3[2] + s3[3])));
                 const float rinv = rsqrtf(ss * (1.0f / DM) + RMS_EPS);
 #pragma unroll
@@ -101,8 +105,9 @@
                                              : proj + (size_t)row * PLD + (col - 512);
                     *(u32x4*)dst = w;
                 }
-                asm volatile("" ::: "memory");
             }
+            asm volatile("" ::: "memory");
+        }
     }
 };
 struct EpiE {
@@ -130,6 +135,7 @@
     }
     __device__ __forceinline__ void operator()(const f32x4 (&acc)[2][2][4][2], const Unit& u, int wr, int wc, int fr, int fq) const {
         const int row0 = u.pm * BM + wr * 64 + fr, colt = wc * 32 + 8 * fq;
+        const __amdgpu_buffer_rsrc_t grs = __builtin_amdgcn_make_buffer_rsrc(G, 0, NTOK * 512 * 2, 0x00020000);
 #pragma unroll
         for (int ai = 0; ai < 2; ++ai)
 #pragma unroll
@@ -141,7 +147,7 @@
                     f32x4 v0 = acc[ai][bj][m][0], v1 = acc[ai][bj][m][1];
 #pragma unroll
                     for (int e = 0; e < 4; ++e) { v0[e] = gelu(v0[e]); v1[e] = gelu(v1[e]); }
-                    *(u32x4*)(G + ((size_t)n * 16 + t) * 512 + u.bz * 16 + c0) = pack8(v0, v1);
+                    __builtin_amdgcn_raw_buffer_store_b128(pack8(v0, v1), grs, (unsigned)(((n * 16 + t) * 512 + u.bz * 16 + c0) * 2), 0,   16);
                 }
                 asm volatile("" ::: "memory");
             }
@@ -158,25 +164,27 @@
             const int col = colt + bj * HALF;
             const f32x4 b0 = *(const f32x4*)(bias + col), b1 = *(const f32x4*)(bias + col + 4);
 #pragma unroll
-            for (int ai = 0; ai < 2; ++ai)
+            for (int ai = 0; ai < 2; ++ai) {
+                u32x4 gg[4], zz[4];
+#pragma unroll
+                for (int m = 0; m < 4; ++m) { const int row = row0 + ai * HALF + m * 16; gg[m] = *(const u32x4*)(G + (size_t)row * 512 + col); zz[m] = *(const u32x4*)(proj + (size_t)row * PLD + PC_ZA + col); }
 #pragma unroll
                 for (int m = 0; m < 4; ++m) {
                     const int row = row0 + ai * HALF + m * 16;
-                    const u32x4 gg = *(const u32x4*)(G + (size_t)row * 512 + col);
                     bf16_t* zp = proj + (size_t)row * PLD + PC_ZA + col;
-                    const u32x4 zz = *(const u32x4*)zp;
                     const f32x4 a0 = acc[ai][bj][m][0] + b0, a1 = acc[ai][bj][m][1] + b1;
                     f32x4 o0, o1;
 #pragma unroll
                     for (int e = 0; e < 4; ++e) {
-                        const unsigned gw0 = gg[e >> 1], zw0 = zz[e >> 1], gw1 = gg[2 + (e >> 1)], zw1 = zz[2 + (e >> 1)];
+                        const unsigned gw0 = gg[m][e >> 1], zw0 = zz[m][e >> 1], gw1 = gg[m][2 + (e >> 1)], zw1 = zz[m][2 + (e >> 1)];
                         const float g0 = (e & 1) ? bfh(gw0) : bfl(gw0), z0 = (e & 1) ? bfh(zw0) : bfl(zw0);
                         const float g1 = (e & 1) ? bfh(gw1) : bfl(gw1), z1 = (e & 1) ? bfh(zw1) : bfl(zw1);
                         o0[e] = g0 * sig(a0[e]) * (z0 * sig(z0)); o1[e] = g1 * sig(a1[e]) * (z1 * sig(z1));
                     }
                     if (!dry) *(u32x4*)zp = pack8(o0, o1); else asm volatile("" :: "v"(o0), "v"(o1));
-                    asm volatile("" ::: "memory");
                 }
+                asm volatile("" ::: "memory");
+            }
         }
     }
 };
@@ -186,7 +194,12 @@
     __device__ __forceinline__ void operator()(const f32x4 (&acc)[2][2][4][2], const Unit& u, int wr, int wc, int fr, int fq) const {
         const int row0 = u.pm * BM + wr * 64 + fr, colt = u.pn * BM + wc * 32 + 8 * fq;
 #pragma unroll
-        for (int ai = 0; ai < 2; ++ai)
+        for (int ai = 0; ai < 2; ++ai) {
+            f32x4 xo[4][2][2];
+#pragma unroll
+            for (int m = 0; m < 4; ++m)
+#pragma unroll
+                for (int bj = 0; bj < 2; ++bj) { const size_t off = (size_t)(row0 + ai * HALF + m * 16) * DM + colt + bj * HALF; xo[m][bj][0] = *(const f32x4*)(xold + off); xo[m][bj][1] = *(const f32x4*)(xold + off + 4); }
 #pragma unroll
             for (int m = 0; m < 4; ++m) {
                 const int row = row0 + ai * HALF + m * 16;
@@ -194,15 +207,16 @@
 #pragma unroll
                 for (int bj = 0; bj < 2; ++bj) {
                     const size_t off = (size_t)row * DM + colt + bj * HALF;
-                    const f32x4 n0 = *(const f32x4*)(xold + off) + acc[ai][bj][m][0], n1 = *(const f32x4*)(xold + off + 4) + acc[ai][bj][m][1];
+                    const f32x4 n0 = xo[m][bj][0] + acc[ai][bj][m][0], n1 = xo[m][bj][1] + acc[ai][bj][m][1];
                     if (!dry) { *(f32x4*)(xout + off) = n0; *(f32x4*)(xout + off + 4) = n1;
                     if (write_xb) *(u32x4*)(xb + off) = pack8(n0, n1); }
                     ssl += ((n0[0] * n0[0] + n0[1] * n0[1]) + (n0[2] * n0[2] + n0[3] * n0[3])) + ((n1[0] * n1[0] + n1[1] * n1[1]) + (n1[2] * n1[2] + n1[3] * n1[3]));
                 }
                 ssl += __shfl_xor(ssl, 16); ssl += __shfl_xor(ssl, 32);
                 if (fq == 0 && !dry) sspart[(size_t)row * 16 + u.pn * 4 + wc] = ssl; else asm volatile("" :: "v"(ssl));
-                asm volatile("" ::: "memory");
             }
+            asm volatile("" ::: "memory");
+        }
     }
 };
 
@@ -322,6 +336,7 @@
 
 __device__ __forceinline__ float max3f(float a, float b, float c) { float r; asm("v_max3_f32 %0, %1, %2, %3" : "=v"(r) : "v"(a), "v"(b), "v"(c)); return r; }
 __device__ __forceinline__ float max2f(float a, float b) { float r; asm("v_max_f32_e32 %0, %1, %2" : "=v"(r) : "v"(a), "v"(b)); return r; }
+__device__ __forceinline__ void lds_barrier() { asm volatile("s_waitcnt lgkmcnt(0)" ::: "memory"); __builtin_amdgcn_s_barrier(); asm volatile("" ::: "memory"); }
 struct State { float m, l; f32x4 acc[4]; };
 struct Stage { bf16x8 k00, k01, k10, k11; u32x4 v0, v1, v2, v3; };
 struct Bias { f32x4 b0, b1; };
@@ -363,13 +378,18 @@
     t0 = s0 * C2 + bs.b0; t1 = s1 * C2 + bs.b1;
 }
 
-__device__ __forceinline__ void finish(State& st, bf16_t* outp  , const bf16_t* zp, int lane) {
+struct ZF { u32x2 z[4]; };
+__device__ __forceinline__ ZF load_z(const bf16_t* zp, int lane) { ZF r; const int g = lane >> 4;
+#pragma unroll
+    for (int mt = 0; mt < 4; ++mt) r.z[mt] = *(const u32x2*)(zp + mt * 16 + 4 * g);
+    return r; }
+__device__ __forceinline__ void finish(State& st, bf16_t* outp  , const ZF& zf, int lane) {
     float l = st.l; l += __shfl_xor(l, 16); l += __shfl_xor(l, 32);
     const float rl = 1.0f / l;
     const int g = lane >> 4;
 #pragma unroll
     for (int mt = 0; mt < 4; ++mt) {
-        const u32x2 zz = *(const u32x2*)(zp + mt * 16 + 4 * g);
+        const u32x2 zz = zf.z[mt];
         float o[4];
 #pragma unroll
         for (int e = 0; e < 4; ++e) {
@@ -452,7 +472,7 @@
     issue_b(21, Y); compute(20, A, X); issue_b(22, X); compute(21, B, Y); compute(22, C, X);
 #undef DIL_PARAMS
     bf16_t* outp = dry ? dry + ((size_t)task * 16 + q) * 64 : pb_ + (size_t)(qr + 16 * q) * PLD + PC_QC + h * 64;
-    finish(st, outp, pb_ + (size_t)(qr + 16 * q) * PLD + PC_ZC + h * 64, lane);
+    finish(st, outp, load_z(pb_ + (size_t)(qr + 16 * q) * PLD + PC_ZC + h * 64, lane), lane);
 }
 
 __device__ __forceinline__ void na_task(bf16_t* proj, const float* rpbs, int task, LAS char* vbuf, int lane, bf16_t* dry = nullptr) {
@@ -499,7 +519,7 @@
     issue(6, C); issue_b(4, X); compute(3, D, Y);
     issue(7, D); issue_b(5, Y); compute(4, A, X);
     issue_b(6, X); compute(5, B, Y); issue_b(7, Y); compute(6, C, X); compute(7, D, Y);
-    finish(st, dry ? dry + ((size_t)task * 16 + q) * 64 : pb_ + tq * PLD + PC_QB + h * 64, pb_ + tq * PLD + PC_ZB + h * 64, lane);
+    finish(st, dry ? dry + ((size_t)task * 16 + q) * 64 : pb_ + tq * PLD + PC_QB + h * 64, load_z(pb_ + tq * PLD + PC_ZB + h * 64, lane), lane);
 }
 
 constexpr int NA_IMG = 480 * 128;
@@ -516,36 +536,91 @@
     for (int mt = 0; mt < 4; ++mt) b.v[mt] = Vimg + v0k * 128 + (pp & 1) * 8 + (((mt * 2 + ch) ^ f0) * 16);
     return b;
 }
+struct RState { float m, l; f32x4 acc[4]; f32x4 c0, c1; };
+__device__ __forceinline__ void rstate_init(RState& st, f32x4 mk0, f32x4 mk1) {
+    st.m = 0.f; st.l = 0.f; st.c0 = mk0 * (1.0f / C2); st.c1 = mk1 * (1.0f / C2);
+#pragma unroll
+    for (int mt = 0; mt < 4; ++mt) st.acc[mt] = (f32x4){0.f, 0.f, 0.f, 0.f};
+}
+template <int NT>
+__device__ __forceinline__ void rescale_up(RState& st, float mloc, f32x4 (&t)[NT]) {
+    float mx = max2f(mloc, __shfl_xor(mloc, 16)); mx = max2f(mx, __shfl_xor(mx, 32));
+    const float delta = max2f(mx, 0.f), alpha = __builtin_amdgcn_exp2f(-delta), dc = delta * (1.0f / C2);
+    st.m += delta; st.l *= alpha; st.c0 = st.c0 - dc; st.c1 = st.c1 - dc;
+#pragma unroll
+    for (int mt = 0; mt < 4; ++mt) st.acc[mt] = st.acc[mt] * alpha;
+#pragma unroll
+    for (int j = 0; j < NT; ++j) t[j] = t[j] - delta;
+}
 template <class MF>
-__device__ __forceinline__ void lds_step(State& st, const QF& qf, const LdsBases& B, int so, const Bias& bs, MF maskfn) {
+__device__ __forceinline__ void lds_step(RState& st, const QF& qf, const LdsBases& B, int so, const Bias& bs, MF dynmask) {
     const bf16x8 a00 = *(LAS const bf16x8*)(B.ka + so), a01 = *(LAS const bf16x8*)(B.kb + so);
     const bf16x8 a10 = *(LAS const bf16x8*)(B.ka + so + 2048), a11 = *(LAS const bf16x8*)(B.kb + so + 2048);
-    f32x4 s0 = (f32x4){0.f, 0.f, 0.f, 0.f}, s1 = s0;
+    s16x4 vlo[4], vhi[4];
+#pragma unroll
+    for (int mt = 0; mt < 4; ++mt) { vlo[mt] = vtr(B.v[mt] + so); vhi[mt] = vtr(B.v[mt] + so + 2048); }
+    f32x4 s0 = st.c0, s1 = st.c1;
     s0 = __builtin_amdgcn_mfma_f32_16x16x32_bf16(a00, qf.q0, s0, 0, 0, 0); s0 = __builtin_amdgcn_mfma_f32_16x16x32_bf16(a01, qf.q1, s0, 0, 0, 0);
     s1 = __builtin_amdgcn_mfma_f32_16x16x32_bf16(a10, qf.q0, s1, 0, 0, 0); s1 = __builtin_amdgcn_mfma_f32_16x16x32_bf16(a11, qf.q1, s1, 0, 0, 0);
-    f32x4 t0 = s0 * C2 + bs.b0, t1 = s1 * C2 + bs.b1;
-    maskfn(t0, t1);
-    const float mloc = max2f(max3f(max3f(t0[0], t0[1], t0[2]), t0[3], t1[0]), max3f(t1[1], t1[2], t1[3]));
-    if (__builtin_amdgcn_ballot_w64(mloc > st.m + THR) != 0ull) {
-        float mx = max2f(mloc, __shfl_xor(mloc, 16)); mx = max2f(mx, __shfl_xor(mx, 32));
-        const float mn = max2f(st.m, mx); const float alpha = __builtin_amdgcn_exp2f(st.m - mn);
-        st.m = mn; st.l *= alpha;
-#pragma unroll
-        for (int mt = 0; mt < 4; ++mt) st.acc[mt] = st.acc[mt] * alpha;
-    }
-    const float mn = st.m; f32x4 p0, p1;
-#pragma unroll
-    for (int e = 0; e < 4; ++e) { p0[e] = __builtin_amdgcn_exp2f(t0[e] - mn); p1[e] = __builtin_amdgcn_exp2f(t1[e] - mn); }
+    f32x4 t[2]; t[0] = s0 * C2 + bs.b0; t[1] = s1 * C2 + bs.b1;
+    dynmask(t[0], t[1]);
+    const float mloc = max2f(max3f(max3f(t[0][0], t[0][1], t[0][2]), t[0][3], t[1][0]), max3f(t[1][1], t[1][2], t[1][3]));
+    if (__builtin_amdgcn_ballot_w64(mloc > THR) != 0ull) rescale_up<2>(st, mloc, t);
+    f32x4 p0, p1;
+#pragma unroll
+    for (int e = 0; e < 4; ++e) { p0[e] = __builtin_amdgcn_exp2f(t[0][e]); p1[e] = __builtin_amdgcn_exp2f(t[1][e]); }
     st.l += (((p0[0] + p0[1]) + (p0[2] + p0[3])) + ((p1[0] + p1[1]) + (p1[2] + p1[3])));
     u32x4 pw; pw.x = cvtpk(p0[0], p0[1]); pw.y = cvtpk(p0[2], p0[3]); pw.z = cvtpk(p1[0], p1[1]); pw.w = cvtpk(p1[2], p1[3]);
     const bf16x8 pb = __builtin_bit_cast(bf16x8, pw);
 #pragma unroll
     for (int mt = 0; mt < 4; ++mt) {
-        const s16x4 lo = vtr(B.v[mt] + so), hi = vtr(B.v[mt] + so + 2048);
-        const bf16x8 av = (bf16x8){lo[0], lo[1], lo[2], lo[3], hi[0], hi[1], hi[2], hi[3]};
+        const bf16x8 av = (bf16x8){vlo[mt][0], vlo[mt][1], vlo[mt][2], vlo[mt][3], vhi[mt][0], vhi[mt][1], vhi[mt][2], vhi[mt][3]};
         st.acc[mt] = __builtin_amdgcn_mfma_f32_16x16x32_bf16(av, pb, st.acc[mt], 0, 0, 0);
     }
 }
+template <class MF>
+__device__ __forceinline__ void lds_step2(RState& st, const QF& qf, const LdsBases& B, int so, const Bias& bs0, const Bias& bs1, MF dynmask) {
+    bf16x8 ka[4], kb[4];
+#pragma unroll
+    for (int j = 0; j < 4; ++j) { ka[j] = *(LAS const bf16x8*)(B.ka + so + j * 2048); kb[j] = *(LAS const bf16x8*)(B.kb + so + j * 2048); }
+    s16x4 vv[4][4];
+#pragma unroll
+    for (int mt = 0; mt < 4; ++mt)
+#pragma unroll
+        for (int j = 0; j < 4; ++j) vv[mt][j] = vtr(B.v[mt] + so + j * 2048);
+    f32x4 sc[4];
+#pragma unroll
+    for (int j = 0; j < 4; ++j) sc[j] = __builtin_amdgcn_mfma_f32_16x16x32_bf16(ka[j], qf.q0, (j & 1) ? st.c1 : st.c0, 0, 0, 0);
+#pragma unroll
+    for (int j = 0; j < 4; ++j) sc[j] = __builtin_amdgcn_mfma_f32_16x16x32_bf16(kb[j], qf.q1, sc[j], 0, 0, 0);
+    f32x4 t[4]; t[0] = sc[0] * C2 + bs0.b0; t[1] = sc[1] * C2 + bs0.b1; t[2] = sc[2] * C2 + bs1.b0; t[3] = sc[3] * C2 + bs1.b1;
+    dynmask(t[0], t[1]); dynmask(t[2], t[3]);
+    const float mloc = max2f(max2f(max3f(max3f(t[0][0], t[0][1], t[0][2]), t[0][3], t[1][0]), max3f(t[1][1], t[1][2], t[1][3])), max2f(max3f(max3f(t[2][0], t[2][1], t[2][2]), t[2][3], t[3][0]), max3f(t[3][1], t[3][2], t[3][3])));
+    if (__builtin_amdgcn_ballot_w64(mloc > THR) != 0ull) rescale_up<4>(st, mloc, t);
+    f32x4 p[4];
+#pragma unroll
+    for (int j = 0; j < 4; ++j)
+#pragma unroll
+        for (int e = 0; e < 4; ++e) p[j][e] = __builtin_amdgcn_exp2f(t[j][e]);
+    st.l += ((((p[0][0] + p[0][1]) + (p[0][2] + p[0][3])) + ((p[1][0] + p[1][1]) + (p[1][2] + p[1][3]))) + (((p[2][0] + p[2][1]) + (p[2][2] + p[2][3])) + ((p[3][0] + p[3][1]) + (p[3][2] + p[3][3]))));
+    u32x4 pw, pz; pw.x = cvtpk(p[0][0], p[0][1]); pw.y = cvtpk(p[0][2], p[0][3]); pw.z = cvtpk(p[1][0], p[1][1]); pw.w = cvtpk(p[1][2], p[1][3]);
+    pz.x = cvtpk(p[2][0], p[2][1]); pz.y = cvtpk(p[2][2], p[2][3]); pz.z = cvtpk(p[3][0], p[3][1]); pz.w = cvtpk(p[3][2], p[3][3]);
+    const bf16x8 pb0 = __builtin_bit_cast(bf16x8, pw), pb1 = __builtin_bit_cast(bf16x8, pz);
+#pragma unroll
+    for (int mt = 0; mt < 4; ++mt) {
+        const bf16x8 av0 = (bf16x8){vv[mt][0][0], vv[mt][0][1], vv[mt][0][2], vv[mt][0][3], vv[mt][1][0], vv[mt][1][1], vv[mt][1][2], vv[mt][1][3]};
+        const bf16x8 av1 = (bf16x8){vv[mt][2][0], vv[mt][2][1], vv[mt][2][2], vv[mt][2][3], vv[mt][3][0], vv[mt][3][1], vv[mt][3][2], vv[mt][3][3]};
+        st.acc[mt] = __builtin_amdgcn_mfma_f32_16x16x32_bf16(av0, pb0, st.acc[mt], 0, 0, 0);
+        st.acc[mt] = __builtin_amdgcn_mfma_f32_16x16x32_bf16(av1, pb1, st.acc[mt], 0, 0, 0);
+    }
+}
+__device__ __forceinline__ void finish_r(RState& st, bf16_t* outp, const ZF& zf, int lane) {
+    State s2; s2.m = st.m; s2.l = st.l;
+#pragma unroll
+    for (int mt = 0; mt < 4; ++mt) s2.acc[mt] = st.acc[mt];
+    finish(s2, outp, zf, lane);
+}
+template <int VAR = 0>
 __device__ __forceinline__ void na_block_task(bf16_t* proj, const float* rpbs, int bt, LAS char* lds, int wave, bf16_t* dry) {
     int lane = hw_lane();
     const int jt = bt & 3, rb = (bt >> 2) & 7, h = (bt >> 5) & 7, b = bt >> 8;
@@ -558,7 +633,7 @@
     LAS char* Kimg = lds; LAS char* Vimg = lds + NA_IMG;
     {
         const int kl = lane >> 3, c = lane & 7;
-        for (int ii = wave; ii < nins; ii += 8) {
+        for (int ii = wave; ii < (VAR == 1 ? 0 : nins); ii += 8) {
             const int key = 8 * ii + kl, rl = key >> 5, col = key & 31;
             const bf16_t* row = pb_ + (size_t)((Rb + rl) * 64 + w0 + col) * PLD + h * 64;
             __builtin_amdgcn_global_load_lds((const unsigned*)(row + PC_KB + ((c ^ fK(key)) * 8)), (LAS unsigned*)(Kimg + ii * 1024), 16, 0, 0);
@@ -572,28 +647,30 @@
     const size_t tq = (size_t)(r * 64 + j);
     const bf16_t* qp = pb_ + tq * PLD + PC_QB + h * 64 + g * 8;
     const bf16x8 bq0 = *(const bf16x8*)qp, bq1 = *(const bf16x8*)(qp + 32);
+    const ZF zf = load_z(pb_ + tq * PLD + PC_ZB + h * 64, lane);
     const int col = w0 - j + 32, c4 = col & 3;
     const float* tb = rpbs + (((size_t)c4 * 8 + h) * 15 + (rs - r + 7)) * 64 + (col - c4) + 4 * g;
     const int kc0 = w0 + 4 * g - cs;
-    State st; st.m = MFLOOR; st.l = 0.f;
-#pragma unroll
-    for (int mt = 0; mt < 4; ++mt) st.acc[mt] = (f32x4){0.f, 0.f, 0.f, 0.f};
+    RState st;
+    { f32x4 mk0, mk1;
+#pragma unroll
+      for (int x = 0; x < 4; ++x) { mk0[x] = (unsigned)(kc0 + x) >= 16u ? NEG : 0.f; mk1[x] = (unsigned)(kc0 + 16 + x) >= 16u ? NEG : 0.f; }
+      rstate_init(st, mk0, mk1); }
     Bias bs; bs.b0 = *(const f32x4*)tb; bs.b1 = *(const f32x4*)(tb + 16);
     __syncthreads();
     const int kbase = (rs - Rb) * 32;
     const LdsBases Bn = lds_bases(Kimg, Vimg, kbase + q, kbase + 4 * g + qq, lane);
     QF qf; qf.q0 = bq0; qf.q1 = bq1;
-    auto mk = [=](f32x4& t0, f32x4& t1) {
-#pragma unroll
-        for (int x = 0; x < 4; ++x) { if ((unsigned)(kc0 + x) >= 16u) t0[x] = NEG; if ((unsigned)(kc0 + 16 + x) >= 16u) t1[x] = NEG; } };
-#pragma unroll 2
-    for (int ks = 0; ks < 8; ++ks) {
-        Bias nb = bs; if (ks + 1 < 8) { const float* tp = tb + (ks + 1) * 64; nb.b0 = *(const f32x4*)tp; nb.b1 = *(const f32x4*)(tp + 16); }
-        lds_step(st, qf, Bn, ks * 4096, bs, mk);
-        bs = nb;
-    }
-    finish(st, dry ? dry + (((size_t)bt * 8 + wave) * 16 + q) * 64 : pb_ + tq * PLD + PC_QB + h * 64, pb_ + tq * PLD + PC_ZB + h * 64, lane);
-    __syncthreads();
+    auto mk = [](f32x4&, f32x4&) {};
+    Bias b1; b1.b0 = *(const f32x4*)(tb + 64); b1.b1 = *(const f32x4*)(tb + 64 + 16);
+#pragma unroll 1
+    for (int ks = 0; ks < (VAR == 2 ? 0 : 8); ks += 2) {
+        Bias n0 = bs, n1 = b1; if (VAR != 5 && ks + 2 < 8) { const float* tp = tb + (ks + 2) * 64; n0.b0 = *(const f32x4*)tp; n0.b1 = *(const f32x4*)(tp + 16); n1.b0 = *(const f32x4*)(tp + 64); n1.b1 = *(const f32x4*)(tp + 64 + 16); }
+        lds_step2(st, qf, Bn, ks * 4096, bs, b1, mk);
+        bs = n0; b1 = n1;
+    }
+    if (VAR != 3) finish_r(st, dry ? dry + (((size_t)bt * 8 + wave) * 16 + q) * 64 : pb_ + tq * PLD + PC_QB + h * 64, zf, lane);
+    lds_barrier();
 }
 
 template <class PF>
@@ -619,17 +696,18 @@
     QF qa, qbf;
     { const bf16_t* qp = pb_ + (size_t)(q0 + ra + 16 * q) * PLD + PC_QC + h * 64 + g * 8; qa.q0 = *(const bf16x8*)qp; qa.q1 = *(const bf16x8*)(qp + 32);
       qp += 2 * PLD; qbf.q0 = *(const bf16x8*)qp; qbf.q1 = *(const bf16x8*)(qp + 32); }
-    State sa, sb; sa.m = MFLOOR; sa.l = 0.f; sb.m = MFLOOR; sb.l = 0.f;
-#pragma unroll
-    for (int mt = 0; mt < 4; ++mt) { sa.acc[mt] = (f32x4){0.f, 0.f, 0.f, 0.f}; sb.acc[mt] = (f32x4){0.f, 0.f, 0.f, 0.f}; }
-    const unsigned to2 = (unsigned)((h * 3 + 2) * TBW + TBOFF + 4 * g - 16 * q);
+    const ZF za_ = load_z(pb_ + (size_t)(q0 + ra + 16 * q) * PLD + PC_ZC + h * 64, lane), zb_ = load_z(pb_ + (size_t)(q0 + rb + 16 * q) * PLD + PC_ZC + h * 64, lane);
+    RState sa, sb; { const f32x4 z4 = (f32x4){0.f, 0.f, 0.f, 0.f}; rstate_init(sa, z4, z4); rstate_init(sb, z4, z4); }
+    LAS float* tbs = (LAS float*)(lds + 2 * DIL_IMG);
+    for (int i = wave * 64 + lane; i < 2 * TBW; i += 512) tbs[i] = tbl[(h * 3 + 1) * TBW + i];
+    const LAS float* tl2 = tbs + TBW + TBOFF + 4 * g - 16 * q;
     __syncthreads();
     {
         const bool needm = (q0 - 64 < 0) || (q0 + 15 + 383 - 64 > SEQ - 1);
         const LdsBases Ba = lds_bases(Kimg, Vimg, ra + q, ra + 4 * g + qq, lane), Bb = lds_bases(Kimg, Vimg, rb + q, rb + 4 * g + qq, lane);
 #pragma unroll 2
         for (int ks = 0; ks < (VAR == 3 ? 0 : 12); ++ks) {
-            Bias bs; bs.b0 = *(const f32x4*)(tbl + (to2 + (unsigned)(ks * 32))); bs.b1 = *(const f32x4*)(tbl + (to2 + (unsigned)(ks * 32 + 16)));
+            Bias bs; bs.b0 = *(LAS const f32x4*)(tl2 + ks * 32); bs.b1 = *(LAS const f32x4*)(tl2 + ks * 32 + 16);
             const int u0 = ks * 32;
             auto mk = [&](int pk) { return [=](f32x4& t0, f32x4& t1) { if (needm) {
 #pragma unroll
@@ -638,12 +716,12 @@
             lds_step(sb, qbf, Bb, ks * 4096, bs, mk(q0 + rb + u0 - 64 + 4 * g));
         }
     }
-    __syncthreads();
+    lds_barrier();
     asm volatile("" : "+v"(lane));
 #pragma unroll 1
     for (int t = 0; t < (VAR == 2 ? 0 : 2); ++t) {
         const int q = lane & 15, g = lane >> 4, qq = q >> 2;
-        const unsigned to1 = (unsigned)((h * 3 + 1) * TBW + TBOFF + 4 * g - 4 * q);
+        const LAS float* tl1 = (LAS const float*)(lds + 2 * DIL_IMG) + TBOFF + 4 * g - 4 * q;
         const int c0 = 2 * t;
         if (VAR != 4) stage_keys(pb_, h, PC_KC, PC_VC, 392, [&](int k) { const int cl = k >= 196 ? 1 : 0; return q0 - 256 + c0 + cl + 4 * (k - 196 * cl); }, Kimg, Vimg, lane, wave);
         const int r = t == 0 ? ra : rb, cl = r & 1, kb = cl * 196 + (r >> 2);
@@ -652,7 +730,7 @@
         __syncthreads();
 #pragma unroll 2
         for (int ks = 0; ks < 6; ++ks) {
-            Bias bs; bs.b0 = *(const f32x4*)(tbl + (to1 + (unsigned)(ks * 32))); bs.b1 = *(const f32x4*)(tbl + (to1 + (unsigned)(ks * 32 + 16)));
+            Bias bs; bs.b0 = *(LAS const f32x4*)(tl1 + ks * 32); bs.b1 = *(LAS const f32x4*)(tl1 + ks * 32 + 16);
             const int u0 = ks * 32;
             const int pk = q0 + r + 4 * (u0 - 64 + 4 * g);
             auto mk = [=](f32x4& t0, f32x4& t1) { if (needm) {
@@ -661,7 +739,7 @@
             if (t == 0) lds_step(sa, qa, Bc, ks * 4096, bs, mk);
             else        lds_step(sb, qbf, Bc, ks * 4096, bs, mk);
         }
-        __syncthreads();
+        lds_barrier();
     }
     lane = hw_lane();
     {
@@ -682,7 +760,7 @@
                 s.k[i] = *(const u32x4*)(kbase + off); s.v[i] = *(const u32x4*)(vbase + off); }
             bsn.b0 = *(const f32x4*)(tbl + (to0 + (unsigned)(ks * 32))); bsn.b1 = *(const f32x4*)(tbl + (to0 + (unsigned)(ks * 32 + 16)));
         };
-        auto compute = [&](int ks, const RowStage& s, const Bias& bsn, State& st, const QF& qf) {
+        auto compute = [&](int ks, const RowStage& s, const Bias& bsn, RState& st, const QF& qf) {
             LAS char* Kw = wbuf + (ks & 1) * 8192; LAS char* Vw = Kw + 4096;
 #pragma unroll
             for (int i = 0; i < 4; ++i) { const int key = 8 * i + kl;
@@ -696,14 +774,14 @@
         RowStage A, B; Bias X, Y;
         issue(0, A, X); issue(1, B, Y);
         compute(0, A, X, sa, qa); issue(2, A, X); compute(1, B, Y, sa, qa); issue(3, B, Y); compute(2, A, X, sa, qa); issue(4, A, X); compute(3, B, Y, sa, qa); compute(4, A, X, sa, qa);
-        { const State ts = sa; sa = sb; sb = ts; const QF tq = qa; qa = qbf; qbf = tq; }
+        { const RState ts = sa; sa = sb; sb = ts; const QF tq = qa; qa = qbf; qbf = tq; }
     }
     }
     asm volatile("" : "+v"(lane));
     { const int q = lane & 15;
-    finish(sa, dry ? dry + (((size_t)bt * 16 + ra) * 16 + q) * 64 : pb_ + (size_t)(q0 + ra + 16 * q) * PLD + PC_QC + h * 64, pb_ + (size_t)(q0 + ra + 16 * q) * PLD + PC_ZC + h * 64, lane);
-    finish(sb, dry ? dry + (((size_t)bt * 16 + rb) * 16 + q) * 64 : pb_ + (size_t)(q0 + rb + 16 * q) * PLD + PC_QC + h * 64, pb_ + (size_t)(q0 + rb + 16 * q) * PLD + PC_ZC + h * 64, lane); }
-    __syncthreads();
+    finish_r(sa, dry ? dry + (((size_t)bt * 16 + ra) * 16 + q) * 64 : pb_ + (size_t)(q0 + ra + 16 * q) * PLD + PC_QC + h * 64, za_, lane);
+    finish_r(sb, dry ? dry + (((size_t)bt * 16 + rb) * 16 + q) * 64 : pb_ + (size_t)(q0 + rb + 16 * q) * PLD + PC_QC + h * 64, zb_, lane); }
+    lds_barrier();
 }
 #undef LAS
 }
@@ -732,7 +810,7 @@
 constexpr int RING_BYTES = 131072;
 constexpr int MISC_OFF = RING_BYTES;
 constexpr int LDS_BYTES = 147456;
-static_assert(NWAVES * att::WAVE_LDS <= RING_BYTES && 2 * att::NA_IMG <= RING_BYTES && 2 * att::DIL_IMG <= RING_BYTES, "attention LDS");
+static_assert(NWAVES * att::WAVE_LDS <= RING_BYTES && 2 * att::NA_IMG <= RING_BYTES && 2 * att::DIL_IMG + 2 * att::TBW * 4 <= RING_BYTES, "attention LDS");
 
 #define XB_TMO      128
 #define XB_XCNT(j)  (256  + 64 * (j))
@@ -960,7 +1038,10 @@
 #define INR(k) (lo <= (k) && (k) < hi)
 #define IN(k) (((PHASE_MASK >> ((k) == 7 ? 4 : (k))) & 1) && INR(k))
 #define INL(j) (((PHASE_MASK >> ((j) + 1)) & 1) && INR(pb + (j)))
-#define SEAM(k) do { if (INR(k) && INR((k) + 1)) xcd_barrier(bar, wave_s); } while (0)
+#ifndef REP_BAR
+#define REP_BAR 1
+#endif
+#define SEAM(k) do { if (INR(k) && INR((k) + 1)) for (int rb_ = 0; rb_ < REP_BAR; ++rb_) xcd_barrier(bar, wave_s); } while (0)
 
     bf16_t* proj = (bf16_t*)(ws + OFF_PROJ); bf16_t* xag = (bf16_t*)(ws + OFF_XAG); bf16_t* xb = (bf16_t*)(ws + OFF_XB); float* Ebuf = (float*)(ws + OFF_XB);
     bf16_t* Gb = (bf16_t*)(ws + OFF_G); float* sspart = (float*)(ws + OFF_SS);
@@ -1035,7 +1116,7 @@
                   pg8::EpiE E{Ebuf};
                   pg8::gemm_phase<pg8::EpiE, pg8::OneUnit>(lds, gm, S, E, wave_s); }
                 asm volatile("s_waitcnt vmcnt(0)" ::: "memory"); __syncthreads();
-                {
+                if (!(args.skip & 0x10)) {
                     PHASE_LANES
                     const float* lam_re = args.in[4]; const float* lam_im = args.in[5]; const float* log_dt = args.in[6];
                     LAS float* sx = (LAS float*)lds;
@@ -1070,12 +1151,11 @@
                     }
                 }
                 asm volatile("s_waitcnt vmcnt(0)" ::: "memory"); __syncthreads();
-                { pg8::Gemm gm{xag, TM, 512, 512, 512, (size_t)NCHUNK_TOT * 512, (size_t)256 * 512}; pg8::OneUnit S; S.u = pg8::Unit{b, 0, g};
+                if (!(args.skip & 0x20)) { pg8::Gemm gm{xag, TM, 512, 512, 512, (size_t)NCHUNK_TOT * 512, (size_t)256 * 512}; pg8::OneUnit S; S.u = pg8::Unit{b, 0, g};
                   pg8::EpiY E{Gb};
                   pg8::gemm_phase<pg8::EpiY, pg8::OneUnit>(lds, gm, S, E, wave_s); }
                 asm volatile("s_waitcnt vmcnt(0)" ::: "memory"); __syncthreads();
                 if (wave_s == 0 && hw_lane() == 0) {
-                    __builtin_amdgcn_fence(__ATOMIC_RELEASE, "agent"); asm volatile("s_waitcnt vmcnt(0)" ::: "memory");
                     __hip_atomic_fetch_add(ctl + CW_YDONE + (l * 4 + b) * 64, 1u, __ATOMIC_RELAXED, __HIP_MEMORY_SCOPE_AGENT);
                 }
             }
@@ -1087,6 +1167,9 @@
                     if (vcu < NCHAIN) { nNA = 7; naB = x * 224 + j; naS = 32; nDI = 1; diB = x * 32 + j; diS = 32; nGL = 0; glB = 0; glS = 1; }
                     else { nNA = 1; naB = 896 + x * 32 + j; naS = 32; nDI = 3; diB = NCHAIN + x * 96 + j; diS = 32; nGL = 1; glB = vcu - NCHAIN; glS = 1; }
                 } else { nNA = (1024 - vcu + G - 1) / G; naB = vcu; naS = G; nDI = (512 - vcu + G - 1) / G; diB = vcu; diS = G; nGL = (128 - vcu + G - 1) / G; glB = vcu; glS = G; }
+#ifdef NAVAR
+                if (dry) { for (int i = 0; i < ((args.skip & 2) ? 0 : nNA); ++i) att::na_block_task<NAVAR>(proj, rp, naB + i * naS, (LAS char*)lds, wave_s, dryp); } else
+#endif
 #pragma unroll 1
                 for (int i = 0; i < ((args.skip & 2) ? 0 : nNA); ++i) att::na_block_task(proj, rp, naB + i * naS, (LAS char*)lds, wave_s, dryp);
 #ifdef DILVAR
@@ -1100,7 +1183,6 @@
                     if (wave_s == 0) {
                         unsigned* cw = ctl + CW_YDONE + (l * 4 + bq) * 64; unsigned sp = 0;
                         while (__builtin_amdgcn_readfirstlane(__hip_atomic_load(cw, __ATOMIC_RELAXED, __HIP_MEMORY_SCOPE_AGENT)) < 32u) { __builtin_amdgcn_s_sleep(2); if (++sp > (1u << 22)) break; }
-                        __builtin_amdgcn_fence(__ATOMIC_ACQUIRE, "agent"); asm volatile("s_waitcnt vmcnt(0)" ::: "memory");
                     }
                     __syncthreads();
                     pg8::Gemm gm{Gb, GluT, 512, 512, 512, 0, 0}; pg8::OneUnit S; S.u = pg8::Unit{u >> 1, u & 1, 0};
```

Result: faster. 890.0 us (-3.1%).
